# Kernel optimization log

Hardware: AMD Instinct MI355X
Metric: run time of the kernel (lower is better)

The kernel has to match this reference:

```python
"""One inference step (DEPTH layers) of a hybrid decoder with parallel head groups.

Per layer (pre-RMSNorm, plain residual adds):
  x = x + 1/2 * SwiGLU_1(RMSNorm(x))                         (macaron half-step FFN)
  h = RMSNorm(x); P = h @ w_in, columns split into
      [q (2H*Dh) | k (2H*Dh) | v (H*2Dh) | u (512) | g (512)]
  head group A: differential attention, H=4 heads, each with two softmax maps
      (q1,k1),(q2,k2) of dim Dh=64 and a value of width 2*Dh, causal, with a T5
      relative-position bias (32 log buckets, one table shared by all layers),
      out = (softmax1 - lambda*softmax2) V, per-head RMSNorm, scaled (1-lambda_init)
  head group B: chunked gMLP spatial gating, 4 channel groups of 128:
      u = gelu(u), v = RMSNorm_group(gelu(g)), s = u * (tril(W_s) v + b) within
      128-position chunks
  x = x + concat(A, B) @ w_out
  x = x + 1/2 * SwiGLU_2(RMSNorm(x))
Final RMSNorm.

Inputs:
  x_prompt (BATCH, SEQ, D_MODEL), positions 0..SEQ-1
  x_sample (DEC_BATCH, DEC_SEQ, D_MODEL), positions PAST_LEN..PAST_LEN+DEC_SEQ-1
  cache_k  (DEPTH, N_POOL, PAGE_SIZE, 2*N_HEADS_A, HEAD_DIM)   paged keys (both maps)
  cache_v  (DEPTH, N_POOL, PAGE_SIZE, N_HEADS_A, 2*HEAD_DIM)   paged values
  page_table (DEC_BATCH, PAST_LEN // PAGE_SIZE) int32
  weights (see setup_inputs)
Returns the tuple
  (y_prompt      (BATCH, SEQ, D_MODEL),
   y_sample      (DEC_BATCH, DEC_SEQ, D_MODEL),
   k_prompt      (DEPTH, BATCH, SEQ, 2*N_HEADS_A, HEAD_DIM),
   v_prompt      (DEPTH, BATCH, SEQ, N_HEADS_A, 2*HEAD_DIM),
   k_sample      (DEPTH, DEC_BATCH, DEC_SEQ, 2*N_HEADS_A, HEAD_DIM),
   v_sample      (DEPTH, DEC_BATCH, DEC_SEQ, N_HEADS_A, 2*HEAD_DIM),
   gmlp_v_sample (DEPTH, DEC_BATCH, DEC_SEQ, GMLP_WIDTH))
"""
import math
import jax, jax.numpy as jnp
from jax import lax

D_MODEL = 1024
BATCH = 2
SEQ = 8192
DEPTH = 1
DEC_BATCH = 32
DEC_SEQ = 8
PAST_LEN = 8192
PAGE_SIZE = 128

ATTN_WIDTH = D_MODEL // 2
HEAD_DIM = 64
N_HEADS_A = ATTN_WIDTH // (2 * HEAD_DIM)
N_MAPS = 2 * N_HEADS_A
GMLP_WIDTH = D_MODEL - ATTN_WIDTH
N_GROUPS_B = 4
GROUP_B = GMLP_WIDTH // N_GROUPS_B
CHUNK = 128
IN_WIDTH = 3 * ATTN_WIDTH + 2 * GMLP_WIDTH
D_FF = 2816
N_BUCKETS = 32
MAX_DISTANCE = 128
Q_BLOCK = 128
EPS = 1e-6
NEG = -1e30


def rmsnorm(x, g):
    xf = x.astype(jnp.float32)
    y = xf * lax.rsqrt(jnp.mean(xf * xf, axis=-1, keepdims=True) + EPS)
    return (y * g.astype(jnp.float32)).astype(x.dtype)


def swiglu(h, w_gu, w_down):
    gate, up = jnp.split(h @ w_gu, 2, axis=-1)
    return (jax.nn.silu(gate) * up) @ w_down


def rel_bucket(d):
    n = jnp.maximum(d, 0)
    max_exact = N_BUCKETS // 2
    nf = jnp.maximum(n, 1).astype(jnp.float32)
    large = max_exact + (jnp.log(nf / max_exact) / math.log(MAX_DISTANCE / max_exact)
                         * (N_BUCKETS - max_exact)).astype(jnp.int32)
    large = jnp.minimum(large, N_BUCKETS - 1)
    return jnp.where(n < max_exact, n, large)


def diff_attend(q, k, v, q_pos, k_pos, rel_table, lam):
    d = q_pos[:, None] - k_pos[None, :]
    bias = jnp.moveaxis(rel_table.astype(jnp.float32)[rel_bucket(d)], -1, 0)
    logits = jnp.einsum('bqmd,bkmd->bmqk', q.astype(jnp.float32), k.astype(jnp.float32))
    logits = logits * (HEAD_DIM ** -0.5) + bias
    logits = jnp.where(d >= 0, logits, NEG)
    p = jax.nn.softmax(logits, axis=-1)
    b, _, tq, tk = p.shape
    p = p.reshape(b, N_HEADS_A, 2, tq, tk)
    a = p[:, :, 0] - lam * p[:, :, 1]
    return jnp.einsum('bhqk,bkhe->bqhe', a.astype(v.dtype), v)


def chunk_spatial(v, w_s, b_s):
    b, t, _ = v.shape
    n_chunks = -(-t // CHUNK)
    pad = n_chunks * CHUNK - t
    vp = jnp.pad(v, ((0, 0), (0, pad), (0, 0))).reshape(b, n_chunks, CHUNK, N_GROUPS_B, GROUP_B)
    w = w_s * jnp.tril(jnp.ones((CHUNK, CHUNK), w_s.dtype))
    s = jnp.einsum('gij,bcjgd->bcigd', w, vp) + b_s.T[None, None, :, :, None]
    return s.reshape(b, n_chunks * CHUNK, GMLP_WIDTH)[:, :t]


def layer_forward(x, attend, lam, lam_init, nf1, wf1gu, wf1d, nm, w_in, subln, gnorm,
                  w_s, b_s, w_out, nf2, wf2gu, wf2d):
    b, t, _ = x.shape
    x = x + 0.5 * swiglu(rmsnorm(x, nf1), wf1gu, wf1d)
    h = rmsnorm(x, nm)
    q, k, v, u_pre, g_pre = jnp.split(
        h @ w_in, [ATTN_WIDTH, 2 * ATTN_WIDTH, 3 * ATTN_WIDTH, 3 * ATTN_WIDTH + GMLP_WIDTH], axis=-1)
    q = q.reshape(b, t, N_MAPS, HEAD_DIM)
    k = k.reshape(b, t, N_MAPS, HEAD_DIM)
    v = v.reshape(b, t, N_HEADS_A, 2 * HEAD_DIM)
    o = attend(q, k, v, lam)
    o = (rmsnorm(o, subln) * (1.0 - lam_init)).reshape(b, t, ATTN_WIDTH)
    u = jax.nn.gelu(u_pre)
    gv = rmsnorm(jax.nn.gelu(g_pre).reshape(b, t, N_GROUPS_B, GROUP_B),
                 gnorm.reshape(N_GROUPS_B, GROUP_B)).reshape(b, t, GMLP_WIDTH)
    s = u * chunk_spatial(gv, w_s, b_s)
    x = x + jnp.concatenate([o, s], axis=-1) @ w_out
    x = x + 0.5 * swiglu(rmsnorm(x, nf2), wf2gu, wf2d)
    return x, k, v, gv


def setup_inputs(seed: int = 0) -> dict:
    key = jax.random.key(seed)
    ks = jax.random.split(key, 26)
    f32 = jnp.float32
    n_pages = PAST_LEN // PAGE_SIZE
    n_used = DEC_BATCH * n_pages
    n_pool = (n_used * 5) // 4
    nrm = lambda k, shape, s: jax.random.normal(k, shape, f32) * s
    gain = lambda k, shape: 1.0 + 0.02 * jax.random.normal(k, shape, f32)
    page_table = jax.random.permutation(ks[0], n_pool)[:n_used].reshape(DEC_BATCH, n_pages).astype(jnp.int32)
    return {
        "x_prompt": nrm(ks[1], (BATCH, SEQ, D_MODEL), 1.0),
        "x_sample": nrm(ks[2], (DEC_BATCH, DEC_SEQ, D_MODEL), 1.0),
        "cache_k": nrm(ks[3], (DEPTH, n_pool, PAGE_SIZE, N_MAPS, HEAD_DIM), 1.0),
        "cache_v": nrm(ks[4], (DEPTH, n_pool, PAGE_SIZE, N_HEADS_A, 2 * HEAD_DIM), 1.0),
        "page_table": page_table,
        "rel_table": nrm(ks[5], (N_BUCKETS, N_MAPS), 0.5),
        "norm_ffn1": gain(ks[6], (DEPTH, D_MODEL)),
        "w_ffn1_gu": nrm(ks[7], (DEPTH, D_MODEL, 2 * D_FF), D_MODEL ** -0.5),
        "w_ffn1_down": nrm(ks[8], (DEPTH, D_FF, D_MODEL), D_FF ** -0.5),
        "norm_mix": gain(ks[9], (DEPTH, D_MODEL)),
        "w_in": nrm(ks[10], (DEPTH, D_MODEL, IN_WIDTH), D_MODEL ** -0.5),
        "lambda_q1": nrm(ks[11], (DEPTH, HEAD_DIM), 0.1),
        "lambda_k1": nrm(ks[12], (DEPTH, HEAD_DIM), 0.1),
        "lambda_q2": nrm(ks[13], (DEPTH, HEAD_DIM), 0.1),
        "lambda_k2": nrm(ks[14], (DEPTH, HEAD_DIM), 0.1),
        "subln": gain(ks[15], (DEPTH, 2 * HEAD_DIM)),
        "gmlp_norm": gain(ks[16], (DEPTH, GMLP_WIDTH)),
        "w_spatial": nrm(ks[17], (DEPTH, N_GROUPS_B, CHUNK, CHUNK), CHUNK ** -0.5),
        "b_spatial": gain(ks[18], (DEPTH, N_GROUPS_B, CHUNK)),
        "w_out": nrm(ks[19], (DEPTH, D_MODEL, D_MODEL), D_MODEL ** -0.5),
        "norm_ffn2": gain(ks[20], (DEPTH, D_MODEL)),
        "w_ffn2_gu": nrm(ks[21], (DEPTH, D_MODEL, 2 * D_FF), D_MODEL ** -0.5),
        "w_ffn2_down": nrm(ks[22], (DEPTH, D_FF, D_MODEL), D_FF ** -0.5),
        "norm_final": gain(ks[23], (D_MODEL,)),
    }


def reference(x_prompt, x_sample, cache_k, cache_v, page_table, rel_table, norm_ffn1, w_ffn1_gu,
              w_ffn1_down, norm_mix, w_in, lambda_q1, lambda_k1, lambda_q2, lambda_k2, subln,
              gmlp_norm, w_spatial, b_spatial, w_out, norm_ffn2, w_ffn2_gu, w_ffn2_down, norm_final):
    bs = x_sample.shape[0]
    t_p = x_prompt.shape[1]
    t_s = x_sample.shape[1]
    n_pages = page_table.shape[1]
    past_len = n_pages * cache_k.shape[2]
    pos_p = jnp.arange(t_p, dtype=jnp.int32)
    pos_s = past_len + jnp.arange(t_s, dtype=jnp.int32)
    kpos_s = jnp.arange(past_len + t_s, dtype=jnp.int32)

    def attend_prompt(q, k, v, lam):
        b = q.shape[0]
        nb = t_p // Q_BLOCK
        qb = jnp.moveaxis(q.reshape(b, nb, Q_BLOCK, N_MAPS, HEAD_DIM), 1, 0)
        pb = pos_p.reshape(nb, Q_BLOCK)
        ob = lax.map(lambda a: diff_attend(a[0], k, v, a[1], pos_p, rel_table, lam), (qb, pb))
        return jnp.moveaxis(ob, 0, 1).reshape(b, t_p, N_HEADS_A, 2 * HEAD_DIM)

    xp, xs = x_prompt, x_sample
    kp_l, vp_l, ks_l, vs_l, gs_l = [], [], [], [], []
    for l in range(DEPTH):
        lam_init = 0.8 - 0.6 * math.exp(-0.3 * l)
        lam = (jnp.exp(jnp.sum(lambda_q1[l].astype(jnp.float32) * lambda_k1[l].astype(jnp.float32)))
               - jnp.exp(jnp.sum(lambda_q2[l].astype(jnp.float32) * lambda_k2[l].astype(jnp.float32)))
               + lam_init)
        ck, cv = cache_k[l], cache_v[l]

        def attend_sample(q, k, v, lam, ck=ck, cv=cv):
            k_past = ck[page_table].reshape(bs, past_len, N_MAPS, HEAD_DIM).astype(k.dtype)
            v_past = cv[page_table].reshape(bs, past_len, N_HEADS_A, 2 * HEAD_DIM).astype(v.dtype)
            k_all = jnp.concatenate([k_past, k], axis=1)
            v_all = jnp.concatenate([v_past, v], axis=1)
            return diff_attend(q, k_all, v_all, pos_s, kpos_s, rel_table, lam)

        w = (norm_ffn1[l], w_ffn1_gu[l], w_ffn1_down[l], norm_mix[l], w_in[l], subln[l],
             gmlp_norm[l], w_spatial[l], b_spatial[l], w_out[l], norm_ffn2[l], w_ffn2_gu[l],
             w_ffn2_down[l])
        xp, kp, vp, _ = layer_forward(xp, attend_prompt, lam, lam_init, *w)
        xs, kn, vn, gn = layer_forward(xs, attend_sample, lam, lam_init, *w)
        kp_l.append(kp)
        vp_l.append(vp)
        ks_l.append(kn)
        vs_l.append(vn)
        gs_l.append(gn)

    y_prompt = rmsnorm(xp, norm_final)
    y_sample = rmsnorm(xs, norm_final)
    k_prompt = jnp.stack(kp_l)
    v_prompt = jnp.stack(vp_l)
    k_sample = jnp.stack(ks_l)
    v_sample = jnp.stack(vs_l)
    gmlp_v_sample = jnp.stack(gs_l)
    return (y_prompt, y_sample, k_prompt, v_prompt, k_sample, v_sample, gmlp_v_sample)
```

## Files before the change

### kernel.hip

```cpp
#include <hip/hip_runtime.h>
#include <cstdio>
#include <cstdint>

#define LAS __attribute__((address_space(3)))
#define GAS __attribute__((address_space(1)))
typedef unsigned short bf16_t;
typedef short bf16x8 __attribute__((ext_vector_type(8)));
typedef short s16x4 __attribute__((ext_vector_type(4)));
typedef float f32x2 __attribute__((ext_vector_type(2)));
typedef float f32x4 __attribute__((ext_vector_type(4)));
typedef float f32x16 __attribute__((ext_vector_type(16)));
typedef unsigned u32x2 __attribute__((ext_vector_type(2)));
typedef unsigned u32x4 __attribute__((ext_vector_type(4)));

constexpr int DM = 1024, SEQ = 8192, MP = 16384, MS = 256, MT = 16640, DFF = 2816, NGU = 5632, NIN = 2560, AW = 512;
constexpr int NPAGES = 64, PAGE = 128;
constexpr float EPS = 1e-6f, LOG2E = 1.4426950408889634f, C2 = 0.125f * 1.4426950408889634f;
constexpr float LAM_INIT = 0.2f;
constexpr int NWAVES = 8;
#ifndef MK_N_LAUNCHES
#define MK_N_LAUNCHES 1
#endif
constexpr int N_LAUNCHES = MK_N_LAUNCHES;
constexpr int PER_PHASE = 10;

constexpr size_t O_Y = 0, O_KP = (size_t)MT * DM, O_VP = O_KP + (size_t)MP * AW, O_KS = O_VP + (size_t)MP * AW, O_VS = O_KS + (size_t)MS * AW, O_GS = O_VS + (size_t)MS * AW, O_END = O_GS + (size_t)MS * AW;

constexpr size_t MiB = 1u << 20;
constexpr size_t WS_CTL = 0, CTL_ZERO_BYTES = 1 * MiB;
constexpr size_t WS_WGU1 = 2 * MiB, WS_WD1 = 13 * MiB, WS_WIN = 19 * MiB, WS_WOUT = 24 * MiB, WS_WGU2 = 26 * MiB, WS_WD2 = 37 * MiB;
constexpr size_t WS_WTRIL = 43 * MiB, WS_BTAB = 43 * MiB + 256 * 1024, WS_SSQ = 44 * MiB, WS_SPART = 46 * MiB;
constexpr size_t WS_XB = 64 * MiB, WS_Q = 100 * MiB, WS_K = 120 * MiB, WS_V = 140 * MiB, WS_U = 160 * MiB, WS_GV = 180 * MiB, WS_MIX = 200 * MiB;
constexpr size_t WS_X1 = 240 * MiB, WS_H = 320 * MiB, WS_END = 416 * MiB;
constexpr int CW_TMO = 0, CW_BAR = 4096;
constexpr int SPART_F = 16 + 16 + 16 * 128;

constexpr int RING_BYTES = 131072;
constexpr int LDSCTL_OFF = RING_BYTES, MISC_OFF = LDSCTL_OFF + 320;
constexpr int RSTAB_OFF = RING_BYTES + 512;
constexpr int GX_OFF = RSTAB_OFF + 6144;
constexpr int LDS_BYTES = 147456;
static_assert(GX_OFF + 8192 <= LDS_BYTES, "LDS map");

__device__ __forceinline__ unsigned cvt_pk_bf16(float lo, float hi) { unsigned r; asm("v_cvt_pk_bf16_f32 %0, %1, %2" : "=v"(r) : "v"(lo), "v"(hi)); return r; }
__device__ __forceinline__ float bf2f(bf16_t v) { return __uint_as_float((unsigned)v << 16); }
__device__ __forceinline__ float silu_f(float x) { return x * __builtin_amdgcn_rcpf(1.f + __builtin_amdgcn_exp2f(-x * LOG2E)); }
__device__ __forceinline__ float gelu_f(float x) { const float z2 = x * (1.5957691216f + 0.0713548163f * x * x); return x * __builtin_amdgcn_rcpf(1.f + __builtin_amdgcn_exp2f(-z2 * LOG2E)); }
__device__ __forceinline__ float wave_sum(float v) {
#pragma unroll
    for (int o = 1; o < 64; o <<= 1) v += __shfl_xor(v, o);
    return v;
}
#define LDS_WAIT() asm volatile("s_waitcnt lgkmcnt(0)" ::: "memory")
#define VM_WAIT() asm volatile("s_waitcnt vmcnt(0)" ::: "memory")

namespace pg8 {
constexpr int BM = 256, BK = 64, HALF = 128, HTB = HALF * BK * 2, STAGE_BYTES = 8 * HTB, NXCD = 8, WGM = 8;
__host__ __device__ __forceinline__ int lds_byte(int r, int c) { const int st = (r >> 4) * 2 + (c >> 5), rr = r & 15, cc = c & 31, ob = rr * 64 + cc * 2; return st * 1024 + (ob ^ (((ob >> 9) & 1) << 5)); }
__host__ __device__ __forceinline__ void stage_rc(int b, int& R, int& C) { const int st = b / 1024, sb = b % 1024, swz = sb ^ (((sb >> 9) & 1) << 5); R = (st >> 1) * 16 + swz / 64; C = (st & 1) * 32 + (swz % 64) / 2; }
__host__ __device__ __forceinline__ int perm32(int rho) { const int n = rho >> 4, i = rho & 15; return 8 * (i >> 2) + 4 * n + (i & 3); }

struct Unit { int pm, pn, idx; };
struct Gemm { const bf16_t* A; const bf16_t* Bt; int M, N, K; };

struct StaticOrder {
    int nM, nN, nwg, G, c;
    __host__ __device__ void init(int M, int N, int G_, int c_) { nM = M / BM; nN = N / BM; nwg = nM * nN; G = G_; c = c_; }
    __host__ __device__ bool next(int i, Unit& u) const {
        const long L = (long)i * G + c; if (L >= nwg) return false;
        int wgid = (int)L; { const int q = nwg / NXCD, r = nwg % NXCD, xcd = wgid % NXCD, off = wgid / NXCD; wgid = (xcd < r ? xcd * (q + 1) : r * (q + 1) + (xcd - r) * q) + off; }
        const int nig = WGM * nN, gid = wgid / nig, fm = gid * WGM, gsz = (nM - fm) < WGM ? (nM - fm) : WGM;
        u.pm = fm + ((wgid % nig) % gsz); u.pn = (wgid % nig) / gsz; u.idx = i; return true;
    }
    __device__ __forceinline__ void a_ready(const Unit&) const {}
    __device__ __forceinline__ void done(const Unit&) const {}
};

struct EpiSwiGLU {
    static constexpr bool PERM = true, AFTER_DRAIN = false;
    bf16_t* H; const LAS float* rstab;
    __device__ __forceinline__ void operator()(const f32x4 (&acc)[2][2][4][2], const Unit& u, int wr, int wc, int fr, int fq) const {
        const int col0 = u.pn * 128 + wc * 32 + 8 * fq;
#pragma unroll
        for (int ai = 0; ai < 2; ++ai)
#pragma unroll
            for (int m = 0; m < 4; ++m) {
                const int rin = ai * HALF + wr * 64 + m * 16 + fr; const float rs = rstab[u.idx * 256 + rin];
                float h[8];
#pragma unroll
                for (int n = 0; n < 2; ++n)
#pragma unroll
                    for (int j = 0; j < 4; ++j) h[n * 4 + j] = silu_f(acc[ai][0][m][n][j] * rs) * (acc[ai][1][m][n][j] * rs);
                u32x4 w; w.x = cvt_pk_bf16(h[0], h[1]); w.y = cvt_pk_bf16(h[2], h[3]); w.z = cvt_pk_bf16(h[4], h[5]); w.w = cvt_pk_bf16(h[6], h[7]);
                *(u32x4*)(H + (size_t)(u.pm * BM + rin) * DFF + col0) = w;
            }
    }
};
struct EpiResid {
    static constexpr bool PERM = true, AFTER_DRAIN = false;
    const float* xold; float* xnew; bf16_t* xb; float* ssq; float alpha;
    __device__ __forceinline__ void operator()(const f32x4 (&acc)[2][2][4][2], const Unit& u, int wr, int wc, int fr, int fq) const {
        const int col0 = u.pn * BM + wc * 32 + 8 * fq;
#pragma unroll
        for (int ai = 0; ai < 2; ++ai)
#pragma unroll
            for (int m = 0; m < 4; ++m) {
                const int row = u.pm * BM + ai * HALF + wr * 64 + m * 16 + fr; const size_t off = (size_t)row * DM + col0; float ss = 0.f;
#pragma unroll
                for (int bj = 0; bj < 2; ++bj) {
                    const f32x4 o0 = *(const f32x4*)(xold + off + bj * HALF), o1 = *(const f32x4*)(xold + off + bj * HALF + 4);
                    const f32x4 n0 = o0 + acc[ai][bj][m][0] * alpha, n1 = o1 + acc[ai][bj][m][1] * alpha;
                    *(f32x4*)(xnew + off + bj * HALF) = n0; *(f32x4*)(xnew + off + bj * HALF + 4) = n1;
                    ss += (n0[0] * n0[0] + n0[1] * n0[1]) + (n0[2] * n0[2] + n0[3] * n0[3]) + (n1[0] * n1[0] + n1[1] * n1[1]) + (n1[2] * n1[2] + n1[3] * n1[3]);
                    u32x4 w; w.x = cvt_pk_bf16(n0[0], n0[1]); w.y = cvt_pk_bf16(n0[2], n0[3]); w.z = cvt_pk_bf16(n1[0], n1[1]); w.w = cvt_pk_bf16(n1[2], n1[3]);
                    *(u32x4*)(xb + off + bj * HALF) = w;
                }
                ss += __shfl_xor(ss, 16); ss += __shfl_xor(ss, 32);
                if (fq == 0) ssq[(size_t)row * 16 + u.pn * 4 + wc] = ss;
                asm volatile("" ::: "memory");
            }
    }
};
struct EpiWin {
    static constexpr bool PERM = true, AFTER_DRAIN = false;
    bf16_t *Qb, *Kb, *Vb, *Ub, *GVb; float* out; const float* gnorm; const LAS float* rstab; LAS float* gx;
    __device__ __forceinline__ void operator()(const f32x4 (&acc)[2][2][4][2], const Unit& u, int wr, int wc, int fr, int fq) const {
        const int kind = u.pn >> 1;
        const int cbase = (u.pn & 1) * 256 + wc * 32 + 8 * fq;
        if (kind == 4) {
#pragma unroll
            for (int ai = 0; ai < 2; ++ai)
#pragma unroll
                for (int m = 0; m < 4; ++m) {
                    const int rin = ai * HALF + wr * 64 + m * 16 + fr; const float rs = rstab[u.idx * 256 + rin];
#pragma unroll
                    for (int bj = 0; bj < 2; ++bj) {
                        float ss = 0.f;
#pragma unroll
                        for (int n = 0; n < 2; ++n)
#pragma unroll
                            for (int j = 0; j < 4; ++j) { const float g = gelu_f(acc[ai][bj][m][n][j] * rs); ss += g * g; }
                        ss += __shfl_xor(ss, 16); ss += __shfl_xor(ss, 32);
                        if (fq == 0) gx[(rin * 2 + bj) * 4 + wc] = ss;
                    }
                }
            asm volatile("s_waitcnt lgkmcnt(0)\n\ts_barrier" ::: "memory");
        }
#pragma unroll
        for (int ai = 0; ai < 2; ++ai)
#pragma unroll
            for (int m = 0; m < 4; ++m) {
                const int rin = ai * HALF + wr * 64 + m * 16 + fr; const int row = u.pm * BM + rin; const float rs = rstab[u.idx * 256 + rin];
#pragma unroll
                for (int bj = 0; bj < 2; ++bj) {
                    const int col = cbase + bj * HALF;
                    f32x4 v0 = acc[ai][bj][m][0] * rs, v1 = acc[ai][bj][m][1] * rs;
                    bf16_t* dst;
                    if (kind == 0) { v0 = v0 * C2; v1 = v1 * C2; dst = Qb; }
                    else if (kind == 1 || kind == 2) {
                        dst = (kind == 1) ? Kb : Vb;
                        float* o = out + ((row < MP) ? ((kind == 1 ? O_KP : O_VP) + (size_t)row * AW) : ((kind == 1 ? O_KS : O_VS) + (size_t)(row - MP) * AW)) + col;
                        *(f32x4*)o = v0; *(f32x4*)(o + 4) = v1;
                    } else if (kind == 3) {
#pragma unroll
                        for (int j = 0; j < 4; ++j) { v0[j] = gelu_f(v0[j]); v1[j] = gelu_f(v1[j]); }
                        dst = Ub;
                    } else {
                        const LAS f32x4* gp = (const LAS f32x4*)(gx + (rin * 2 + bj) * 4); const f32x4 p = *gp;
                        const float rg = __builtin_amdgcn_rsqf(((p[0] + p[1]) + (p[2] + p[3])) * (1.f / 128.f) + EPS);
                        const f32x4 g0 = *(const f32x4*)(gnorm + col), g1 = *(const f32x4*)(gnorm + col + 4);
#pragma unroll
                        for (int j = 0; j < 4; ++j) { v0[j] = gelu_f(v0[j]) * rg * g0[j]; v1[j] = gelu_f(v1[j]) * rg * g1[j]; }
                        dst = GVb;
                        if (row >= MP) { float* o = out + O_GS + (size_t)(row - MP) * AW + col; *(f32x4*)o = v0; *(f32x4*)(o + 4) = v1; }
                    }
                    u32x4 w; w.x = cvt_pk_bf16(v0[0], v0[1]); w.y = cvt_pk_bf16(v0[2], v0[3]); w.z = cvt_pk_bf16(v1[0], v1[1]); w.w = cvt_pk_bf16(v1[2], v1[3]);
                    *(u32x4*)(dst + (size_t)row * AW + col) = w;
                }
                asm volatile("" ::: "memory");
            }
    }
};

template <class Epi, class Sched, bool ALIGN_EPI = false, bool SP2 = true>
__device__ __forceinline__ void gemm_phase(LAS unsigned char* lds, const Gemm g, const Sched& S, const Epi& E) {
    const int tid = threadIdx.x, wid = __builtin_amdgcn_readfirstlane(tid >> 6), lane = tid & 63, wr = wid >> 2, wc = wid & 3, fr = lane & 15, fq = lane >> 4;
    const int K = g.K, nt = K / BK;
    unsigned voffA[2], voffB[2];
#pragma unroll
    for (int i = 0; i < 2; ++i) { int R, C; stage_rc(tid * 16 + i * 8192, R, C); const int Rb = Epi::PERM ? ((R & ~31) + perm32(R & 31)) : R;
        voffA[i] = (unsigned)(R * K + C) * 2u; voffB[i] = (unsigned)(Rb * K + C) * 2u; }
    const size_t kstep = (size_t)(BK * 2);
    const size_t hstep = (size_t)HALF * K * 2;
    const size_t tstep = 2 * hstep;
    const unsigned ldsw = (unsigned)wid * 1024u;
    const int aoff = lds_byte(wr * 64 + fr, fq * 8), boff = lds_byte(wc * 32 + fr, fq * 8);
#define PG8_SA(b, h) (((b) * 2 + (h)) * HTB)
#define PG8_SB(b, h) ((4 + (b) * 2 + (h)) * HTB)
#define PG8_STAGE(bufoff, gbase, voff) do { _Pragma("unroll") for (int _i = 0; _i < 2; ++_i) \
        __builtin_amdgcn_global_load_lds((const unsigned*)((const char*)(gbase) + (voff)[_i]), (LAS unsigned*)(lds + (bufoff) + ldsw + _i * 8192), 16, 0, 0); } while (0)
#define PG8_LDA(dst, b, h) do { _Pragma("unroll") for (int m = 0; m < 4; ++m) _Pragma("unroll") for (int k = 0; k < 2; ++k) dst[m][k] = *(const LAS bf16x8*)(lds + PG8_SA(b, h) + aoff + m * 2048 + k * 1024); } while (0)
#define PG8_LDB(dst, b, h) do { _Pragma("unroll") for (int n = 0; n < 2; ++n) _Pragma("unroll") for (int k = 0; k < 2; ++k) dst[n][k] = *(const LAS bf16x8*)(lds + PG8_SB(b, h) + boff + n * 2048 + k * 1024); } while (0)
#define PG8_MMA(ai, bj, At, Bt) do { __builtin_amdgcn_s_setprio(1); _Pragma("unroll") for (int m = 0; m < 4; ++m) _Pragma("unroll") for (int n = 0; n < 2; ++n) _Pragma("unroll") for (int k = 0; k < 2; ++k) \
        acc[ai][bj][m][n] = __builtin_amdgcn_mfma_f32_16x16x32_bf16(Bt[n][k], At[m][k], acc[ai][bj][m][n], 0, 0, 0); __builtin_amdgcn_s_setprio(0); } while (0)
#define PG8_WAIT_V(n) asm volatile("s_waitcnt vmcnt(" #n ")" ::: "memory")
#define PG8_WAIT_L(n) asm volatile("s_waitcnt lgkmcnt(" #n ")" ::: "memory")
#define PG8_BAR __builtin_amdgcn_s_barrier()
#define PG8_SCHED __builtin_amdgcn_sched_barrier(0)
    Unit cur, nxt; int ui = 0;
    if (!S.next(0, cur)) return;
    f32x4 acc[2][2][4][2];
#pragma unroll
    for (int a = 0; a < 2; ++a)
#pragma unroll
        for (int b = 0; b < 2; ++b)
#pragma unroll
            for (int m = 0; m < 4; ++m)
#pragma unroll
                for (int n = 0; n < 2; ++n) acc[a][b][m][n] = (f32x4){0.f, 0.f, 0.f, 0.f};
    bf16x8 At[4][2], B0[2][2], B1[2][2];
    const char* cA = (const char*)g.A + (size_t)cur.pm * tstep; const char* cB = (const char*)g.Bt + (size_t)cur.pn * tstep;
    S.a_ready(cur);
    PG8_STAGE(PG8_SB(0, 0), cB, voffB); PG8_STAGE(PG8_SB(0, 1), cB + hstep, voffB); PG8_STAGE(PG8_SA(0, 0), cA, voffA); PG8_STAGE(PG8_SA(0, 1), cA + hstep, voffA);
    if (wr == 1) PG8_BAR;
    PG8_WAIT_V(2); PG8_BAR;
    PG8_STAGE(PG8_SB(1, 0), cB + kstep, voffB); PG8_STAGE(PG8_SA(1, 0), cA + kstep, voffA); PG8_STAGE(PG8_SB(1, 1), cB + hstep + kstep, voffB);
    PG8_WAIT_V(6); PG8_BAR;
    for (;;) {
        const bool has_next = S.next(ui + 1, nxt);
        const char* nA = has_next ? (const char*)g.A + (size_t)nxt.pm * tstep : cA; const char* nB = has_next ? (const char*)g.Bt + (size_t)nxt.pn * tstep : cB;
        for (int t = 0; t < nt; t += 2) {
            const bool last = (t == nt - 2);
            const char* a1 = cA + (size_t)(t + 1) * kstep;
            const char* a2 = last ? nA : cA + (size_t)(t + 2) * kstep; const char* b2 = last ? nB : cB + (size_t)(t + 2) * kstep;
            const char* a3 = a2 + kstep; const char* b3 = b2 + kstep;
            if (last && has_next) S.a_ready(nxt);
            PG8_LDB(B0, 0, 0); PG8_LDB(B1, 0, 1); PG8_SCHED; PG8_LDA(At, 0, 0); PG8_STAGE(PG8_SA(1, 1), a1 + hstep, voffA);
            PG8_WAIT_V(8); PG8_WAIT_L(0); PG8_BAR; PG8_MMA(0, 0, At, B0); PG8_MMA(0, 1, At, B1); PG8_BAR; PG8_SCHED;
            PG8_LDA(At, 0, 1); PG8_STAGE(PG8_SB(0, 0), b2, voffB); PG8_STAGE(PG8_SB(0, 1), b2 + hstep, voffB); PG8_STAGE(PG8_SA(0, 0), a2, voffA);
            PG8_WAIT_V(8); PG8_WAIT_L(0); PG8_BAR; PG8_MMA(1, 0, At, B0); PG8_MMA(1, 1, At, B1); PG8_BAR; PG8_SCHED;
            PG8_LDB(B0, 1, 0); PG8_LDB(B1, 1, 1); PG8_SCHED; PG8_LDA(At, 1, 0); PG8_STAGE(PG8_SA(0, 1), a2 + hstep, voffA);
            PG8_WAIT_V(8); PG8_WAIT_L(0); PG8_BAR; PG8_MMA(0, 0, At, B0); PG8_MMA(0, 1, At, B1); PG8_BAR; PG8_SCHED;
            PG8_LDA(At, 1, 1); PG8_STAGE(PG8_SB(1, 0), b3, voffB); PG8_STAGE(PG8_SB(1, 1), b3 + hstep, voffB); PG8_STAGE(PG8_SA(1, 0), a3, voffA);
            PG8_WAIT_V(8); PG8_WAIT_L(0); PG8_BAR; PG8_MMA(1, 0, At, B0); PG8_MMA(1, 1, At, B1); PG8_BAR; PG8_SCHED;
        }
        if constexpr (ALIGN_EPI) { if (wr == 0) PG8_BAR; }
        E(acc, cur, wr, wc, fr, fq); S.done(cur);
        if (!has_next) break;
#pragma unroll
        for (int a = 0; a < 2; ++a)
#pragma unroll
            for (int b = 0; b < 2; ++b)
#pragma unroll
                for (int m = 0; m < 4; ++m)
#pragma unroll
                    for (int n = 0; n < 2; ++n) acc[a][b][m][n] = (f32x4){0.f, 0.f, 0.f, 0.f};
        cur = nxt; cA = nA; cB = nB; ++ui;
        if constexpr (ALIGN_EPI) { if (wr == 1) PG8_BAR; }
    }
    PG8_WAIT_V(0);
    if constexpr (!ALIGN_EPI) { if (wr == 0) PG8_BAR; }
    PG8_BAR;
#undef PG8_SA
#undef PG8_SB
#undef PG8_STAGE
#undef PG8_LDA
#undef PG8_LDB
#undef PG8_MMA
#undef PG8_WAIT_V
#undef PG8_WAIT_L
#undef PG8_BAR
#undef PG8_SCHED
}
}

#define XB_TMO      128
#define XB_XCNT(j)  (256  + 64 * (j))
#define XB_XSUB(j)  (1280 + 64 * (j))
#define XB_XGEN(j)  (2304 + 64 * (j))
#define XB_TOP      3328
#define XB_TOPGEN   3392
#define XCD_BAR_WORDS 3456
#define XB_SPIN_CAP (1u << 18)
__device__ __forceinline__ unsigned xb_ld(unsigned* p)              { return __hip_atomic_load(p, __ATOMIC_RELAXED, __HIP_MEMORY_SCOPE_AGENT); }
__device__ __forceinline__ unsigned xb_add(unsigned* p, unsigned v) { return __hip_atomic_fetch_add(p, v, __ATOMIC_RELAXED, __HIP_MEMORY_SCOPE_AGENT); }
__device__ __forceinline__ unsigned xb_xcc_id() { return (unsigned)__builtin_amdgcn_s_getreg((3 << 11) | 20) & 0xFu; }
#define XB_SPIN(cond, bar) do { unsigned _sp = 0; while (cond) { __builtin_amdgcn_s_sleep(1); \
    if ((++_sp & 255u) == 0u) { if (xb_ld(&(bar)[XB_TMO])) break; if (_sp > XB_SPIN_CAP) { atomicAdd(&(bar)[XB_TMO], 1u); break; } } } } while (0)
struct XcdBarrier { unsigned* bar; unsigned x; volatile LAS unsigned* st; };
__device__ __forceinline__ XcdBarrier xcd_barrier_post(unsigned* bar, volatile LAS unsigned* st) {
    XcdBarrier b; b.bar = bar; b.x = xb_xcc_id(); b.st = st;
    if (threadIdx.x == 0) (void)xb_add(&bar[XB_XCNT(b.x)], 1u);
    return b;
}
__device__ __forceinline__ void xcd_barrier_complete(unsigned* bar, unsigned x, unsigned& nloc, unsigned& nx) {
    const unsigned G = gridDim.x * gridDim.y * gridDim.z;
    unsigned sum, cnt, mine, sp = 0u;
    for (;;) {
        sum = 0u; cnt = 0u; mine = 0u;
#pragma unroll
        for (unsigned j = 0; j < 16; ++j) { const unsigned c = xb_ld(&bar[XB_XCNT(j)]); sum += c; cnt += (c > 0u) ? 1u : 0u; mine = (j == x) ? c : mine; }
        if (sum == G) break;
        __builtin_amdgcn_s_sleep(1);
        if ((++sp & 255u) == 0u) { if (xb_ld(&bar[XB_TMO])) break; if (sp > XB_SPIN_CAP) { atomicAdd(&bar[XB_TMO], 1u); break; } }
    }
    nloc = mine > 0u ? mine : 1u; nx = cnt > 0u ? cnt : 1u;
}
__device__ __forceinline__ void xcd_barrier(const XcdBarrier& b) {
    asm volatile("s_waitcnt vmcnt(0)" ::: "memory");
    __syncthreads();
    if (threadIdx.x == 0) {
        unsigned* bar = b.bar;
        __builtin_amdgcn_s_waitcnt(0);
        unsigned nloc = b.st[0], nx = b.st[1];
        if (nloc == 0u) { xcd_barrier_complete(bar, b.x, nloc, nx); b.st[0] = nloc; b.st[1] = nx; }
        const unsigned old = xb_add(&bar[XB_XSUB(b.x)], 1u);
        const unsigned gen = old / nloc;
        if (old + 1u == (gen + 1u) * nloc) {
            __builtin_amdgcn_fence(__ATOMIC_RELEASE, "agent");
            asm volatile("s_waitcnt vmcnt(0)" ::: "memory");
            const unsigned og = xb_add(&bar[XB_TOP], 1u);
            const unsigned tg = og / nx;
            if (og + 1u == (tg + 1u) * nx) xb_add(&bar[XB_TOPGEN], 1u);
            else XB_SPIN(xb_ld(&bar[XB_TOPGEN]) == tg, bar);
            __builtin_amdgcn_fence(__ATOMIC_ACQUIRE, "agent");
            xb_add(&bar[XB_XGEN(b.x)], 1u);
            asm volatile("s_waitcnt vmcnt(0)" ::: "memory");
        } else {
            XB_SPIN(xb_ld(&bar[XB_XGEN(b.x)]) == gen, bar);
            __builtin_amdgcn_fence(__ATOMIC_ACQUIRE, "agent");
            asm volatile("s_waitcnt vmcnt(0)" ::: "memory");
        }
    }
    __syncthreads();
}

struct Args { const float* in[24]; const int* page_table; float* out; unsigned char* ws; int ph_lo, ph_hi, li, pad; };
enum { I_XP = 0, I_XS, I_CK, I_CV, I_PT, I_REL, I_NF1, I_WGU1, I_WD1, I_NM, I_WIN, I_LQ1, I_LK1, I_LQ2, I_LK2, I_SUBLN, I_GNORM, I_WS, I_BS, I_WOUT, I_NF2, I_WGU2, I_WD2, I_NFIN };

struct Frame {
    LAS unsigned char* lds; volatile LAS unsigned* MISC; unsigned* ctl;
    int tid, lane, wave, vcu, G;
    unsigned char* ws; float* out;
};

__device__ __forceinline__ void p0_transpose_item(const float* W, int K, int N, bf16_t* WT, int drow0, int k0, int n0, const float* gain, LAS float* scr, int lane) {
#pragma unroll 8
    for (int i = 0; i < 32; ++i) { const int kk = 2 * i + (lane >> 5); float v = W[(size_t)(k0 + kk) * N + n0 + (lane & 31)]; if (gain) v *= gain[k0 + kk]; scr[kk * 33 + (lane & 31)] = v; }
    LDS_WAIT(); asm volatile("" ::: "memory");
    const int c = lane & 7;
#pragma unroll
    for (int j = 0; j < 4; ++j) { const int n = (lane >> 3) + 8 * j; const LAS float* s = scr + (8 * c) * 33 + n;
        u32x4 o; o.x = cvt_pk_bf16(s[0 * 33], s[1 * 33]); o.y = cvt_pk_bf16(s[2 * 33], s[3 * 33]); o.z = cvt_pk_bf16(s[4 * 33], s[5 * 33]); o.w = cvt_pk_bf16(s[6 * 33], s[7 * 33]);
        *(u32x4*)(WT + (size_t)(drow0 + n) * K + k0 + 8 * c) = o; }
    LDS_WAIT(); asm volatile("" ::: "memory");
}
__device__ __forceinline__ int gu_drow(int n0) { return (n0 < DFF) ? ((n0 >> 7) * 256 + (n0 & 127)) : (((n0 - DFF) >> 7) * 256 + 128 + ((n0 - DFF) & 127)); }

__device__ __forceinline__ void p0_prologue(Frame& F, const Args& a) {
    LAS float* scr = (LAS float*)(F.lds + F.wave * 16384);
    const int gw = F.vcu * NWAVES + F.wave, NGW = F.G * NWAVES;
    constexpr int I_GU = (DM / 64) * (NGU / 32), I_DN = (DFF / 64) * (DM / 32), I_IN = (DM / 64) * (NIN / 32), I_OUT = (DM / 64) * (DM / 32);
    constexpr int NITEMS = 2 * I_GU + 2 * I_DN + I_IN + I_OUT;
    for (int it = gw; it < NITEMS; it += NGW) {
        int r = it;
        if (r < I_GU) { const int nb = NGU / 32, k0 = 64 * (r / nb), n0 = 32 * (r % nb); p0_transpose_item(a.in[I_WGU1], DM, NGU, (bf16_t*)(F.ws + WS_WGU1), gu_drow(n0), k0, n0, a.in[I_NF1], scr, F.lane); continue; } r -= I_GU;
        if (r < I_GU) { const int nb = NGU / 32, k0 = 64 * (r / nb), n0 = 32 * (r % nb); p0_transpose_item(a.in[I_WGU2], DM, NGU, (bf16_t*)(F.ws + WS_WGU2), gu_drow(n0), k0, n0, a.in[I_NF2], scr, F.lane); continue; } r -= I_GU;
        if (r < I_DN) { const int nb = DM / 32, k0 = 64 * (r / nb), n0 = 32 * (r % nb); p0_transpose_item(a.in[I_WD1], DFF, DM, (bf16_t*)(F.ws + WS_WD1), n0, k0, n0, nullptr, scr, F.lane); continue; } r -= I_DN;
        if (r < I_DN) { const int nb = DM / 32, k0 = 64 * (r / nb), n0 = 32 * (r % nb); p0_transpose_item(a.in[I_WD2], DFF, DM, (bf16_t*)(F.ws + WS_WD2), n0, k0, n0, nullptr, scr, F.lane); continue; } r -= I_DN;
        if (r < I_IN) { const int nb = NIN / 32, k0 = 64 * (r / nb), n0 = 32 * (r % nb); p0_transpose_item(a.in[I_WIN], DM, NIN, (bf16_t*)(F.ws + WS_WIN), n0, k0, n0, a.in[I_NM], scr, F.lane); continue; } r -= I_IN;
        { const int nb = DM / 32, k0 = 64 * (r / nb), n0 = 32 * (r % nb); p0_transpose_item(a.in[I_WOUT], DM, DM, (bf16_t*)(F.ws + WS_WOUT), n0, k0, n0, nullptr, scr, F.lane); }
    }
    bf16_t* XB = (bf16_t*)(F.ws + WS_XB); float* SSQ = (float*)(F.ws + WS_SSQ);
    for (int m = gw; m < MT; m += NGW) {
        const float* xrow = (m < MP) ? a.in[I_XP] + (size_t)m * DM : a.in[I_XS] + (size_t)(m - MP) * DM;
        const f32x4* xr = (const f32x4*)xrow + F.lane; f32x4 v[4]; float s = 0.f;
#pragma unroll
        for (int j = 0; j < 4; ++j) { v[j] = xr[64 * j]; s += (v[j].x * v[j].x + v[j].y * v[j].y) + (v[j].z * v[j].z + v[j].w * v[j].w); }
        s = wave_sum(s);
        u32x2* o8 = (u32x2*)(XB + (size_t)m * DM) + F.lane;
#pragma unroll
        for (int j = 0; j < 4; ++j) { u32x2 w; w.x = cvt_pk_bf16(v[j].x, v[j].y); w.y = cvt_pk_bf16(v[j].z, v[j].w); o8[64 * j] = w; }
        if (F.lane < 16) SSQ[(size_t)m * 16 + F.lane] = (F.lane == 0) ? s : 0.f;
    }
    const int gt = F.vcu * 512 + F.tid, NGT = F.G * 512;
    bf16_t* WT = (bf16_t*)(F.ws + WS_WTRIL);
    for (int e = gt; e < 4 * 128 * 128; e += NGT) { const int i = (e >> 7) & 127, j = e & 127; const float w = (j <= i) ? a.in[I_WS][e] : 0.f; WT[e] = (bf16_t)(cvt_pk_bf16(w, 0.f) & 0xffffu); }
    float* BT = (float*)(F.ws + WS_BTAB);
    for (int e = gt; e < 8 * 128; e += NGT) { const int m = e >> 7, d = e & 127; int bk;
        if (d < 16) bk = d; else { bk = 16 + (int)(__logf((float)d * (1.f / 16.f)) / 2.0794415416798357f * 16.f); if (bk > 31) bk = 31; }
        BT[e] = a.in[I_REL][bk * 8 + m] * LOG2E; }
}

template <class Sched> __device__ __forceinline__ void rstab_fill(Frame& F, const Sched& S) {
    LAS float* rstab = (LAS float*)(F.lds + RSTAB_OFF); const float* SSQ = (const float*)(F.ws + WS_SSQ);
    pg8::Unit u;
    for (int i = 0; i < 6 && S.next(i, u); ++i) {
        if ((i & 1) == (F.tid >> 8)) { const int r = F.tid & 255; const f32x4* p = (const f32x4*)(SSQ + (size_t)(u.pm * 256 + r) * 16);
            const f32x4 a = p[0], b = p[1], c = p[2], d = p[3]; const f32x4 s = (a + b) + (c + d);
            rstab[i * 256 + r] = __builtin_amdgcn_rsqf(((s[0] + s[1]) + (s[2] + s[3])) * (1.f / DM) + EPS); }
    }
    __syncthreads();
}

__device__ __forceinline__ void mini_gemm_resid(Frame& F, const bf16_t* A, const bf16_t* Bt, int K, const float* xold, int xoff, float* xnew, bf16_t* xb, float alpha) {
    LAS float* red = (LAS float*)F.lds;
    LAS float* ssr = (LAS float*)(F.lds + 32768);
    float* SSQ = (float*)(F.ws + WS_SSQ);
    const int fr = F.lane & 15, fq = F.lane >> 4, kw = K / 8;
    for (int t = F.vcu; t < 256; t += F.G) {
        const int rb = t >> 4, cb = t & 15;
        f32x4 acc[4];
#pragma unroll
        for (int n = 0; n < 4; ++n) acc[n] = (f32x4){0.f, 0.f, 0.f, 0.f};
        const bf16_t* ap = A + (size_t)(MP + 16 * rb + fr) * K + F.wave * kw + 8 * fq;
        const bf16_t* bp = Bt + (size_t)(64 * cb + fr) * K + F.wave * kw + 8 * fq;
        for (int s = 0; s < kw; s += 32) {
            const bf16x8 af = *(const bf16x8*)(ap + s);
#pragma unroll
            for (int n = 0; n < 4; ++n) { const bf16x8 bf = *(const bf16x8*)(bp + (size_t)16 * n * K + s); acc[n] = __builtin_amdgcn_mfma_f32_16x16x32_bf16(bf, af, acc[n], 0, 0, 0); }
        }
#pragma unroll
        for (int n = 0; n < 4; ++n) *(LAS f32x4*)(red + (F.wave * 64 + F.lane) * 16 + n * 4) = acc[n];
        __syncthreads();
        const int e = 2 * F.wave;
        f32x2 sum = (f32x2){0.f, 0.f};
#pragma unroll
        for (int w = 0; w < 8; ++w) { const f32x2 p = *(const LAS f32x2*)(red + (w * 64 + F.lane) * 16 + e); sum += p; }
        const int row = MP + 16 * rb + fr, col = 64 * cb + 16 * (e >> 2) + 4 * fq + (e & 3);
        const size_t off = (size_t)row * DM + col;
        const f32x2 xo = *(const f32x2*)(xold + off - (size_t)xoff * DM); const f32x2 xn = xo + sum * alpha;
        *(f32x2*)(xnew + off) = xn; *(unsigned*)(xb + off) = cvt_pk_bf16(xn[0], xn[1]);
        float ss = xn[0] * xn[0] + xn[1] * xn[1]; ss += __shfl_xor(ss, 16); ss += __shfl_xor(ss, 32);
        if (fq == 0) ssr[F.wave * 16 + fr] = ss;
        __syncthreads();
        if (F.tid < 16) { float s = 0.f;
#pragma unroll
            for (int w = 0; w < 8; ++w) s += ssr[w * 16 + F.tid];
            SSQ[(size_t)(MP + 16 * rb + F.tid) * 16 + cb] = s; }
        __syncthreads();
    }
}

namespace att {
typedef LAS const char* lds_cptr;
typedef short v4i16_t __attribute__((ext_vector_type(4)));
__device__ __forceinline__ int crow(int r, int hi) { return (r & 3) + 8 * (r >> 2) + 4 * hi; }
__device__ __forceinline__ void glds16(const void* gsrc, unsigned lds_dst) { unsigned keep;
    asm volatile("s_mov_b32 %0, m0\n\ts_mov_b32 m0, %2\n\ts_nop 0\n\tglobal_load_lds_dwordx4 %1, off\n\ts_mov_b32 m0, %0" : "=&s"(keep) : "v"(gsrc), "s"(lds_dst) : "memory"); }
__device__ __forceinline__ s16x4 vtr(lds_cptr p) { return __builtin_bit_cast(s16x4, __builtin_amdgcn_ds_read_tr16_b64_v4i16((LAS v4i16_t*)p)); }
#define MX3(a, b, c) __builtin_fmaxf(__builtin_fmaxf((a), (b)), (c))
__device__ __forceinline__ float rowmax32(const f32x16& p0, const f32x16& p1) {
    float a = MX3(p0[0], p0[1], p1[0]), b = MX3(p0[2], p0[3], p1[1]); a = MX3(a, p1[2], p1[3]);
#pragma unroll
    for (int r = 4; r < 16; r += 4) { a = MX3(a, p0[r], p0[r + 1]); b = MX3(b, p0[r + 2], p0[r + 3]); a = MX3(a, p1[r], p1[r + 1]); b = MX3(b, p1[r + 2], p1[r + 3]); }
    const float m = __builtin_fmaxf(a, b);
    return __builtin_fmaxf(m, __shfl_xor(m, 32));
}
#define WAIT_BAR(N) asm volatile("s_waitcnt vmcnt(" #N ") lgkmcnt(0)\n\ts_barrier" ::: "memory")
constexpr int BUFB = 32768, NBUF = 3;
constexpr int L_WSF = 98304, L_LINV = 98304 + 2048, L_BTAB = 98304 + 4096, L_MISC = 98304 + 8192;
constexpr float THR = 6.0f;

__device__ __forceinline__ void attn_unit(int b, int h, int qb, const bf16_t* Qb, const bf16_t* Kb, const bf16_t* Vb, bf16_t* MIX, const float* subln, float lam, LAS unsigned char* lds) {
    const int tid = threadIdx.x, lane = tid & 63, r32 = lane & 31, hi = lane >> 5; const int wid = __builtin_amdgcn_readfirstlane(tid >> 6);
    const int mi = wid >> 2, sub = wid & 3;
    const int q0 = qb * 128, qw = q0 + 32 * sub, NT = (q0 + 128) / 64;
    const size_t rowbase = (size_t)b * SEQ;
    const unsigned lds0 = (unsigned)(uintptr_t)lds;
    const bf16_t* ksrc0 = Kb + (rowbase + lane) * AW + (2 * h) * 64 + wid * 8;
    const bf16_t* ksrc1 = ksrc0 + 64;
    const bf16_t* vsrc0 = Vb + (rowbase + 16 * (wid & 3) + (lane >> 2)) * AW + h * 128 + (wid >> 2) * 32 + (lane & 3) * 8;
    const bf16_t* vsrc1 = vsrc0 + 64;
#define DMA_TILE(t, boff) do { const size_t go_ = (size_t)(t) * 64 * AW; const unsigned bo_ = lds0 + (boff) + wid * 1024; \
        glds16(ksrc0 + go_, (unsigned)__builtin_amdgcn_readfirstlane(bo_)); glds16(ksrc1 + go_, (unsigned)__builtin_amdgcn_readfirstlane(bo_ + 8192)); \
        glds16(vsrc0 + go_, (unsigned)__builtin_amdgcn_readfirstlane(bo_ + 16384)); glds16(vsrc1 + go_, (unsigned)__builtin_amdgcn_readfirstlane(bo_ + 16384 + 8192)); } while (0)
    VM_WAIT();
    DMA_TILE(0, 0); DMA_TILE(1, BUFB);
    bf16x8 qr[4];
    { const bf16_t* Qw = Qb + (rowbase + qw + r32) * AW + (2 * h + mi) * 64 + hi * 8;
#pragma unroll
      for (int d0 = 0; d0 < 4; ++d0) qr[d0] = *(const bf16x8*)(Qw + d0 * 16); }
    LAS float* wsf = (LAS float*)(lds + L_WSF) + wid * 64;
    const LAS float* bt = (const LAS float*)(lds + L_BTAB) + (2 * h + mi) * 128;
    const float b31 = bt[127];
    float mhat = -INFINITY, l_reg = 0.f;
    f32x16 o[4];
#pragma unroll
    for (int d = 0; d < 4; ++d) o[d] = f32x16{};
    const lds_cptr kp0 = (lds_cptr)lds + mi * 8192 + hi * 1024 + r32 * 16;
    const lds_cptr vp0 = (lds_cptr)lds + 16384 + ((lane >> 4) & 1) * 32 + (lane & 3) * 8 + (4 * hi + ((lane & 15) >> 2)) * 64;
    int sl = 0, sl2 = 2 * BUFB;
#pragma unroll 1
    for (int t = 0; t < NT; ++t) {
        if (t + 1 < NT) WAIT_BAR(4); else WAIT_BAR(0);
        if (t + 2 < NT) DMA_TILE(t + 2, sl2);
        const int k0 = 64 * t;
        if (k0 <= qw + 31) {
            f32x16 p0 = f32x16{}, p1 = f32x16{};
#pragma unroll
            for (int d0 = 0; d0 < 4; ++d0) {
                const bf16x8 k0f = *(const LAS bf16x8*)(kp0 + sl + d0 * 2048), k1f = *(const LAS bf16x8*)(kp0 + sl + d0 * 2048 + 512);
                p0 = __builtin_amdgcn_mfma_f32_32x32x16_bf16(k0f, qr[d0], p0, 0, 0, 0); p1 = __builtin_amdgcn_mfma_f32_32x32x16_bf16(k1f, qr[d0], p1, 0, 0, 0);
            }
            float cadd = b31;
            if (k0 + 63 > qw - 113) {
                cadd = 0.f; const int dq = qw + r32 - k0 - 4 * hi;
#pragma unroll
                for (int r = 0; r < 16; ++r) { const int d0_ = dq - ((r & 3) + 8 * (r >> 2)), d1_ = d0_ - 32;
                    p0[r] = (d0_ < 0) ? -INFINITY : p0[r] + bt[d0_ > 127 ? 127 : d0_];
                    p1[r] = (d1_ < 0) ? -INFINITY : p1[r] + bt[d1_ > 127 ? 127 : d1_]; }
            }
            const float rm = rowmax32(p0, p1) + cadd;
            if (__any(rm > mhat + THR)) {
                const float mnew = __builtin_fmaxf(mhat, rm); const float f = __builtin_amdgcn_exp2f(mhat - mnew); mhat = mnew; l_reg *= f;
                if (hi == 0) wsf[r32] = f;
                LDS_WAIT();
#pragma unroll
                for (int r = 0; r < 16; ++r) { const float fr_ = wsf[crow(r, hi)];
#pragma unroll
                    for (int d = 0; d < 4; ++d) o[d][r] *= fr_; }
            }
            const float nm = cadd - mhat; float sacc = 0.f;
#pragma unroll
            for (int r = 0; r < 16; ++r) { p0[r] = __builtin_amdgcn_exp2f(p0[r] + nm); p1[r] = __builtin_amdgcn_exp2f(p1[r] + nm); sacc += p0[r] + p1[r]; }
            l_reg += sacc;
            u32x4 pw[4];
#pragma unroll
            for (int j = 0; j < 4; ++j) { pw[0][j] = cvt_pk_bf16(p0[2 * j], p0[2 * j + 1]); pw[1][j] = cvt_pk_bf16(p0[8 + 2 * j], p0[8 + 2 * j + 1]);
                                          pw[2][j] = cvt_pk_bf16(p1[2 * j], p1[2 * j + 1]); pw[3][j] = cvt_pk_bf16(p1[8 + 2 * j], p1[8 + 2 * j + 1]); }
#pragma unroll
            for (int ks = 0; ks < 4; ++ks)
#pragma unroll
                for (int d = 0; d < 4; ++d) {
                    const s16x4 lo = vtr(vp0 + sl + d * 4096 + ks * 1024), hh = vtr(vp0 + sl + d * 4096 + ks * 1024 + 512);
                    const bf16x8 vf = (bf16x8){lo[0], lo[1], lo[2], lo[3], hh[0], hh[1], hh[2], hh[3]};
                    o[d] = __builtin_amdgcn_mfma_f32_32x32x16_bf16(__builtin_bit_cast(bf16x8, pw[ks]), vf, o[d], 0, 0, 0);
                }
        }
        sl = (sl == 2 * BUFB) ? 0 : sl + BUFB; sl2 = (sl2 == 2 * BUFB) ? 0 : sl2 + BUFB;
    }
    l_reg += __shfl_xor(l_reg, 32);
    WAIT_BAR(0);
    LAS float* linv = (LAS float*)(lds + L_LINV);
    if (hi == 0) linv[(mi * 4 + sub) * 32 + r32] = l_reg;
    LAS float* stg = (LAS float*)lds + sub * 4096;
    if (mi == 1) {
#pragma unroll
        for (int r = 0; r < 16; ++r)
#pragma unroll
            for (int d = 0; d < 4; ++d) stg[crow(r, hi) * 128 + d * 32 + r32] = o[d][r];
    }
    WAIT_BAR(0);
    if (mi == 0) {
        float sg[4];
#pragma unroll
        for (int d = 0; d < 4; ++d) sg[d] = subln[d * 32 + r32] * (1.f - LAM_INIT);
        bf16_t* dst = MIX + (rowbase + qw) * DM + h * 128 + r32;
#pragma unroll
        for (int r = 0; r < 16; ++r) { const int row = crow(r, hi);
            const float a = __builtin_amdgcn_rcpf(linv[sub * 32 + row]), bq = lam * __builtin_amdgcn_rcpf(linv[(4 + sub) * 32 + row]);
            float v[4]; float ss = 0.f;
#pragma unroll
            for (int d = 0; d < 4; ++d) { v[d] = o[d][r] * a - bq * stg[row * 128 + d * 32 + r32]; ss += v[d] * v[d]; }
            ss += __shfl_xor(ss, 1); ss += __shfl_xor(ss, 2); ss += __shfl_xor(ss, 4); ss += __shfl_xor(ss, 8); ss += __shfl_xor(ss, 16);
            const float sc = __builtin_amdgcn_rsqf(ss * (1.f / 128.f) + EPS);
#pragma unroll
            for (int d = 0; d < 4; ++d) dst[(size_t)row * DM + d * 32] = (bf16_t)(cvt_pk_bf16(v[d] * sc * sg[d], 0.f) & 0xffffu);
        }
    }
    WAIT_BAR(0);
#undef DMA_TILE
}

__device__ __forceinline__ void spatial_unit(int c, int g, const bf16_t* GVb, const bf16_t* Ub, const bf16_t* WT, const float* bs, bf16_t* MIX, LAS unsigned char* lds) {
    const int tid = threadIdx.x, lane = tid & 63, r32 = lane & 31, hi = lane >> 5; const int wid = __builtin_amdgcn_readfirstlane(tid >> 6);
    const int ib = wid & 3, chh = wid >> 2;
    const unsigned lds0 = (unsigned)(uintptr_t)lds;
    const size_t row0 = (size_t)c * 128;
    VM_WAIT();
#pragma unroll
    for (int j = 0; j < 4; ++j) { const int p = wid + 8 * j, jt = p >> 4, db = (p >> 2) & 3, kg = p & 3;
        const bf16_t* src = GVb + (row0 + 64 * jt + 16 * kg + (lane >> 2)) * AW + g * 128 + db * 32 + (lane & 3) * 8;
        glds16(src, (unsigned)__builtin_amdgcn_readfirstlane(lds0 + jt * 16384 + (db * 4 + kg) * 1024)); }
    f32x16 o[2]; o[0] = f32x16{}; o[1] = f32x16{};
    const bf16_t* wrow = WT + ((size_t)g * 128 + 32 * ib + r32) * 128 + 4 * hi;
    WAIT_BAR(0);
    const lds_cptr vp0 = (lds_cptr)lds + ((lane >> 4) & 1) * 32 + (lane & 3) * 8 + (4 * hi + ((lane & 15) >> 2)) * 64;
#pragma unroll 1
    for (int ks = 0; ks < 2 * ib + 2; ++ks) {
        const u32x2 a0 = *(const u32x2*)(wrow + 16 * ks), a1 = *(const u32x2*)(wrow + 16 * ks + 8);
        const u32x4 aw = (u32x4){a0.x, a0.y, a1.x, a1.y};
        const int jt = ks >> 2, kk = ks & 3;
#pragma unroll
        for (int d = 0; d < 2; ++d) { const int db = 2 * chh + d;
            const s16x4 lo = vtr(vp0 + jt * 16384 + db * 4096 + kk * 1024), hh = vtr(vp0 + jt * 16384 + db * 4096 + kk * 1024 + 512);
            const bf16x8 vf = (bf16x8){lo[0], lo[1], lo[2], lo[3], hh[0], hh[1], hh[2], hh[3]};
            o[d] = __builtin_amdgcn_mfma_f32_32x32x16_bf16(__builtin_bit_cast(bf16x8, aw), vf, o[d], 0, 0, 0); }
    }
#pragma unroll
    for (int r = 0; r < 16; ++r) { const int i = 32 * ib + crow(r, hi); const float bi = bs[g * 128 + i];
#pragma unroll
        for (int d = 0; d < 2; ++d) { const int ch = g * 128 + (2 * chh + d) * 32 + r32;
            const float uu = bf2f(Ub[(row0 + i) * AW + ch]);
            MIX[(row0 + i) * DM + 512 + ch] = (bf16_t)(cvt_pk_bf16(uu * (o[d][r] + bi), 0.f) & 0xffffu); } }
    WAIT_BAR(0);
}

__device__ __forceinline__ void sample_stream_unit(int b, int h, int half, const float* ck, const float* cv, const int* pt, const bf16_t* Qb, float* spart, LAS unsigned char* lds) {
    const int tid = threadIdx.x, lane = tid & 63, fr = lane & 15, fq = lane >> 4; const int wid = __builtin_amdgcn_readfirstlane(tid >> 6);
    LAS float* P = (LAS float*)(lds + wid * 4096);
    LAS float* Fv = P + 512;
    const LAS float* btl = (const LAS float*)(lds + L_BTAB);
    LAS float* part = (LAS float*)(lds + 32768);
    bf16x8 qf[2][2];
#pragma unroll
    for (int mi = 0; mi < 2; ++mi)
#pragma unroll
        for (int kk = 0; kk < 2; ++kk) { bf16x8 z = (bf16x8){0, 0, 0, 0, 0, 0, 0, 0};
            if (fr < 8) z = *(const bf16x8*)(Qb + (size_t)(MP + b * 8 + fr) * AW + (2 * h + mi) * 64 + 32 * kk + 8 * fq);
            qf[mi][kk] = z; }
    float m[2] = {-INFINITY, -INFINITY}, ls[2] = {0.f, 0.f};
    f32x2 o[16];
#pragma unroll
    for (int i = 0; i < 16; ++i) o[i] = (f32x2){0.f, 0.f};
#pragma unroll 1
    for (int pg = 0; pg < 4; ++pg) {
        const int pgi = half * 32 + wid * 4 + pg; const int pid = __builtin_amdgcn_readfirstlane(pt[b * NPAGES + pgi]);
#pragma unroll 1
        for (int bt_ = 0; bt_ < 4; ++bt_) {
            const size_t krow0 = (size_t)pid * PAGE + bt_ * 32; const int kpos0 = pgi * PAGE + bt_ * 32;
            f32x4 kr[2][2][2][2];
#pragma unroll
            for (int kb = 0; kb < 2; ++kb)
#pragma unroll
                for (int mi = 0; mi < 2; ++mi)
#pragma unroll
                    for (int kk = 0; kk < 2; ++kk) { const f32x4* p = (const f32x4*)(ck + (krow0 + 16 * kb + fr) * AW + (2 * h + mi) * 64 + 32 * kk + 8 * fq); kr[kb][mi][kk][0] = p[0]; kr[kb][mi][kk][1] = p[1]; }
            f32x2 vv[16];
#pragma unroll
            for (int k = 0; k < 16; ++k) vv[k] = *(const f32x2*)(cv + (krow0 + k) * AW + h * 128 + 2 * lane);
            f32x4 s[2][2];
#pragma unroll
            for (int kb = 0; kb < 2; ++kb)
#pragma unroll
                for (int mi = 0; mi < 2; ++mi) { f32x4 a = (f32x4){0.f, 0.f, 0.f, 0.f};
#pragma unroll
                    for (int kk = 0; kk < 2; ++kk) { const f32x4 x = kr[kb][mi][kk][0], y = kr[kb][mi][kk][1];
                        u32x4 w; w.x = cvt_pk_bf16(x[0], x[1]); w.y = cvt_pk_bf16(x[2], x[3]); w.z = cvt_pk_bf16(y[0], y[1]); w.w = cvt_pk_bf16(y[2], y[3]);
                        a = __builtin_amdgcn_mfma_f32_16x16x32_bf16(__builtin_bit_cast(bf16x8, w), qf[mi][kk], a, 0, 0, 0); }
                    s[kb][mi] = a; }
#pragma unroll
            for (int mi = 0; mi < 2; ++mi) { const LAS float* bt = btl + (2 * h + mi) * 128;
                if (kpos0 > 8048) {
#pragma unroll
                    for (int kb = 0; kb < 2; ++kb)
#pragma unroll
                        for (int j = 0; j < 4; ++j) { int d = SEQ + fr - (kpos0 + 16 * kb + 4 * fq + j); d = d > 127 ? 127 : d; s[kb][mi][j] += bt[d]; }
                } else { const float b31 = bt[127]; s[0][mi] += b31; s[1][mi] += b31; }
            }
            float fsc[2];
#pragma unroll
            for (int mi = 0; mi < 2; ++mi) {
                float bm = __builtin_fmaxf(MX3(s[0][mi][0], s[0][mi][1], s[0][mi][2]), MX3(s[0][mi][3], s[1][mi][0], s[1][mi][1])); bm = MX3(bm, s[1][mi][2], s[1][mi][3]);
                bm = __builtin_fmaxf(bm, __shfl_xor(bm, 16)); bm = __builtin_fmaxf(bm, __shfl_xor(bm, 32));
                const float mnew = __builtin_fmaxf(m[mi], bm); fsc[mi] = __builtin_amdgcn_exp2f(m[mi] - mnew); m[mi] = mnew; ls[mi] *= fsc[mi];
#pragma unroll
                for (int kb = 0; kb < 2; ++kb)
#pragma unroll
                    for (int j = 0; j < 4; ++j) { const float p = __builtin_amdgcn_exp2f(s[kb][mi][j] - mnew); ls[mi] += p; if (fr < 8) P[(16 * kb + 4 * fq + j) * 16 + mi * 8 + fr] = p; }
                if (fr < 8 && fq == 0) Fv[mi * 8 + fr] = fsc[mi];
            }
            LDS_WAIT(); asm volatile("" ::: "memory");
            { const LAS f32x4* fp = (const LAS f32x4*)Fv; const f32x4 f0 = fp[0], f1 = fp[1], f2 = fp[2], f3 = fp[3];
#pragma unroll
              for (int j = 0; j < 4; ++j) { o[j] *= f0[j]; o[4 + j] *= f1[j]; o[8 + j] *= f2[j]; o[12 + j] *= f3[j]; } }
            f32x2 vw[16];
#pragma unroll
            for (int k = 0; k < 16; ++k) vw[k] = *(const f32x2*)(cv + (krow0 + 16 + k) * AW + h * 128 + 2 * lane);
#pragma unroll
            for (int k = 0; k < 16; ++k) { const LAS f32x4* pp = (const LAS f32x4*)(P + k * 16); const f32x4 p0 = pp[0], p1 = pp[1], p2 = pp[2], p3 = pp[3];
#pragma unroll
                for (int j = 0; j < 4; ++j) { o[j] += vv[k] * p0[j]; o[4 + j] += vv[k] * p1[j]; o[8 + j] += vv[k] * p2[j]; o[12 + j] += vv[k] * p3[j]; } }
#pragma unroll
            for (int k = 0; k < 16; ++k) { const LAS f32x4* pp = (const LAS f32x4*)(P + (16 + k) * 16); const f32x4 p0 = pp[0], p1 = pp[1], p2 = pp[2], p3 = pp[3];
#pragma unroll
                for (int j = 0; j < 4; ++j) { o[j] += vw[k] * p0[j]; o[4 + j] += vw[k] * p1[j]; o[8 + j] += vw[k] * p2[j]; o[12 + j] += vw[k] * p3[j]; } }
            LDS_WAIT(); asm volatile("" ::: "memory");
        }
    }
#pragma unroll
    for (int mi = 0; mi < 2; ++mi) { float l = ls[mi]; l += __shfl_xor(l, 16); l += __shfl_xor(l, 32);
        if (fr < 8 && fq == 0) { part[wid * SPART_F + mi * 8 + fr] = m[mi]; part[wid * SPART_F + 16 + mi * 8 + fr] = l; } }
#pragma unroll
    for (int i = 0; i < 16; ++i) *(LAS f32x2*)(part + wid * SPART_F + 32 + i * 128 + 2 * lane) = o[i];
    __syncthreads();
    { const int d = tid & 127, qg = tid >> 7; float* dst = spart + (size_t)((b * 4 + h) * 2 + half) * SPART_F;
#pragma unroll
      for (int e = 0; e < 4; ++e) { const int qm = qg * 4 + e; float mx = -INFINITY;
#pragma unroll
          for (int w = 0; w < 8; ++w) mx = __builtin_fmaxf(mx, part[w * SPART_F + qm]);
          float a = 0.f, l = 0.f;
#pragma unroll
          for (int w = 0; w < 8; ++w) { const float f = __builtin_amdgcn_exp2f(part[w * SPART_F + qm] - mx); a += f * part[w * SPART_F + 32 + qm * 128 + d]; l += f * part[w * SPART_F + 16 + qm]; }
          dst[32 + qm * 128 + d] = a; if (d == 0) { dst[qm] = mx; dst[16 + qm] = l; } } }
    __syncthreads();
}

__device__ __forceinline__ void sample_combine(int b, int h, const float* spart, const bf16_t* Qb, const bf16_t* Kb, const bf16_t* Vb, bf16_t* MIX, const float* subln, float lam, LAS unsigned char* lds) {
    const int tid = threadIdx.x, lane = tid & 63;
    LAS float* SN = (LAS float*)lds;
    LAS float* W0 = SN + 128, *W1 = W0 + 16, *LI = W1 + 16, *PJ = LI + 16;
    const LAS float* btl = (const LAS float*)(lds + L_BTAB);
    const float* s0 = spart + (size_t)((b * 4 + h) * 2) * SPART_F; const float* s1 = s0 + SPART_F;
    if (tid < 128) { const int mi = tid >> 6, q = (tid >> 3) & 7, j = tid & 7; float s = -INFINITY;
        if (j <= q) { const bf16_t* qp = Qb + (size_t)(MP + b * 8 + q) * AW + (2 * h + mi) * 64; const bf16_t* kp = Kb + (size_t)(MP + b * 8 + j) * AW + (2 * h + mi) * 64; float a = 0.f;
            for (int d = 0; d < 64; ++d) a += bf2f(qp[d]) * bf2f(kp[d]);
            s = a + btl[(2 * h + mi) * 128 + (q - j)]; }
        SN[(mi * 8 + q) * 8 + j] = s; }
    __syncthreads();
    if (tid < 16) { const int qm = tid; float mx = __builtin_fmaxf(s0[qm], s1[qm]);
        for (int j = 0; j < 8; ++j) mx = __builtin_fmaxf(mx, SN[qm * 8 + j]);
        const float w0 = __builtin_amdgcn_exp2f(s0[qm] - mx), w1 = __builtin_amdgcn_exp2f(s1[qm] - mx); float l = w0 * s0[16 + qm] + w1 * s1[16 + qm];
        for (int j = 0; j < 8; ++j) { const float p = __builtin_amdgcn_exp2f(SN[qm * 8 + j] - mx); PJ[qm * 8 + j] = p; l += p; }
        W0[qm] = w0; W1[qm] = w1; LI[qm] = 1.f / l; }
    __syncthreads();
    { const int q = tid >> 6, d = 2 * lane; float v[2];
#pragma unroll
      for (int e = 0; e < 2; ++e) { float om[2];
#pragma unroll
          for (int mi = 0; mi < 2; ++mi) { const int qm = mi * 8 + q; float a = W0[qm] * s0[32 + qm * 128 + d + e] + W1[qm] * s1[32 + qm * 128 + d + e];
              for (int j = 0; j <= q; ++j) a += PJ[qm * 8 + j] * bf2f(Vb[(size_t)(MP + b * 8 + j) * AW + h * 128 + d + e]);
              om[mi] = a * LI[qm]; }
          v[e] = om[0] - lam * om[1]; }
      const float ss = wave_sum(v[0] * v[0] + v[1] * v[1]); const float sc = __builtin_amdgcn_rsqf(ss * (1.f / 128.f) + EPS) * (1.f - LAM_INIT);
      *(unsigned*)(MIX + (size_t)(MP + b * 8 + q) * DM + h * 128 + d) = cvt_pk_bf16(v[0] * sc * subln[d], v[1] * sc * subln[d + 1]); }
    __syncthreads();
}
#undef MX3
#undef WAIT_BAR
}

__global__ void __launch_bounds__(NWAVES * 64, 2) mega_fwd(Args args) {
    extern __shared__ __attribute__((aligned(16))) unsigned char lds_raw[];
    Frame F;
    F.lds = (LAS unsigned char*)lds_raw;
    F.MISC = (volatile LAS unsigned*)(F.lds + MISC_OFF);
    F.tid = threadIdx.x; F.lane = F.tid & 63; F.wave = __builtin_amdgcn_readfirstlane(F.tid >> 6);
    F.G = gridDim.x; { const int bx = blockIdx.x; F.vcu = (F.G % 8 == 0) ? (bx % 8) * (F.G / 8) + bx / 8 : bx; }
    F.ws = args.ws; F.out = args.out; F.ctl = (unsigned*)(args.ws + WS_CTL);
    for (int u = F.tid; u < (LDS_BYTES - LDSCTL_OFF) / 4; u += NWAVES * 64) ((LAS unsigned*)(F.lds + LDSCTL_OFF))[u] = 0u;
    __syncthreads();
    XcdBarrier bar; bar.bar = F.ctl + CW_BAR + args.li * XCD_BAR_WORDS; bar.x = 0; bar.st = nullptr;
    if (N_LAUNCHES != PER_PHASE) bar = xcd_barrier_post(F.ctl + CW_BAR + args.li * XCD_BAR_WORDS, F.MISC + 8);
#define GRID_BAR() do { if (N_LAUNCHES != PER_PHASE) xcd_barrier(bar); } while (0)
    const int lo = args.ph_lo, hi = args.ph_hi;
#define IN(k) (lo <= (k) && (k) < hi)
#define BOTH(k) (IN(k) && IN((k) + 1))
    bf16_t* XB = (bf16_t*)(F.ws + WS_XB); bf16_t* Hb = (bf16_t*)(F.ws + WS_H); bf16_t* MIXb = (bf16_t*)(F.ws + WS_MIX);
    bf16_t *Qb = (bf16_t*)(F.ws + WS_Q), *Kb = (bf16_t*)(F.ws + WS_K), *Vb = (bf16_t*)(F.ws + WS_V), *Ub = (bf16_t*)(F.ws + WS_U), *GVb = (bf16_t*)(F.ws + WS_GV);
    float* X1 = (float*)(F.ws + WS_X1); float* SSQ = (float*)(F.ws + WS_SSQ);
    const LAS float* rstab = (const LAS float*)(F.lds + RSTAB_OFF);

    if (IN(0)) { p0_prologue(F, args); if (BOTH(0)) GRID_BAR(); }
    if (IN(1)) {
        pg8::Gemm g{XB, (const bf16_t*)(F.ws + WS_WGU1), MT, NGU, DM}; pg8::StaticOrder S; S.init(MT, NGU, F.G, (int)blockIdx.x);
        rstab_fill(F, S);
        pg8::EpiSwiGLU E{Hb, rstab};
        pg8::gemm_phase<pg8::EpiSwiGLU, pg8::StaticOrder, true, true>(F.lds, g, S, E);
        if (BOTH(1)) GRID_BAR();
    }
    if (IN(2)) {
        pg8::Gemm g{Hb, (const bf16_t*)(F.ws + WS_WD1), MP, DM, DFF}; pg8::StaticOrder S; S.init(MP, DM, F.G, (int)blockIdx.x);
        pg8::EpiResid E{args.in[I_XP], X1, XB, SSQ, 0.5f};
        pg8::gemm_phase<pg8::EpiResid, pg8::StaticOrder, true, true>(F.lds, g, S, E);
        mini_gemm_resid(F, Hb, (const bf16_t*)(F.ws + WS_WD1), DFF, args.in[I_XS], MP, X1, XB, 0.5f);
        if (BOTH(2)) GRID_BAR();
    }
    if (IN(3)) {
        pg8::Gemm g{XB, (const bf16_t*)(F.ws + WS_WIN), MT, NIN, DM}; pg8::StaticOrder S; S.init(MT, NIN, F.G, (int)blockIdx.x);
        rstab_fill(F, S);
        pg8::EpiWin E{Qb, Kb, Vb, Ub, GVb, F.out, args.in[I_GNORM], rstab, (LAS float*)(F.lds + GX_OFF)};
        pg8::gemm_phase<pg8::EpiWin, pg8::StaticOrder, true, true>(F.lds, g, S, E);
        if (BOTH(3)) GRID_BAR();
    }
    if (IN(4)) {
        { const float* BT = (const float*)(F.ws + WS_BTAB); LAS float* btl = (LAS float*)(F.lds + att::L_BTAB); for (int e = F.tid; e < 1024; e += 512) btl[e] = BT[e]; }
        __syncthreads();
        for (int u = F.vcu; u < 256; u += F.G) att::sample_stream_unit(u >> 3, (u >> 1) & 3, u & 1, args.in[I_CK], args.in[I_CV], args.page_table, Qb, (float*)(F.ws + WS_SPART), F.lds);
        for (int u = F.vcu; u < 512; u += F.G) att::spatial_unit(u >> 2, u & 3, GVb, Ub, (const bf16_t*)(F.ws + WS_WTRIL), args.in[I_BS], MIXb, F.lds);
        for (int e = F.vcu * 512 + F.tid; e < MS * AW; e += F.G * 512) { const int r = e >> 9, ch = e & 511, g = ch >> 7, i = r & 7, bb = r >> 3; float a = args.in[I_BS][g * 128 + i];
            for (int j = 0; j <= i; ++j) a += args.in[I_WS][(g * 128 + i) * 128 + j] * F.out[O_GS + (size_t)(bb * 8 + j) * AW + ch];
            const float uu = bf2f(Ub[(size_t)(MP + r) * AW + ch]);
            MIXb[(size_t)(MP + r) * DM + 512 + ch] = (bf16_t)(cvt_pk_bf16(uu * a, 0.f) & 0xffffu); }
        if (BOTH(4)) GRID_BAR();
    }
    if (IN(5)) {
        float lam;
        { const float a = wave_sum(args.in[I_LQ1][F.lane] * args.in[I_LK1][F.lane]), c = wave_sum(args.in[I_LQ2][F.lane] * args.in[I_LK2][F.lane]); lam = __expf(a) - __expf(c) + LAM_INIT; }
        { const float* BT = (const float*)(F.ws + WS_BTAB); LAS float* btl = (LAS float*)(F.lds + att::L_BTAB); for (int e = F.tid; e < 1024; e += 512) btl[e] = BT[e]; }
        __syncthreads();
        for (int u = F.vcu; u < 128; u += F.G) att::sample_combine(u >> 2, u & 3, (const float*)(F.ws + WS_SPART), Qb, Kb, Vb, MIXb, args.in[I_SUBLN], lam, F.lds);
        for (int u = F.vcu; u < 256; u += F.G) { const int bh = u >> 5, s = u & 31;
            att::attn_unit(bh >> 2, bh & 3, 63 - s, Qb, Kb, Vb, MIXb, args.in[I_SUBLN], lam, F.lds);
            att::attn_unit(bh >> 2, bh & 3, s, Qb, Kb, Vb, MIXb, args.in[I_SUBLN], lam, F.lds); }
        if (BOTH(5)) GRID_BAR();
    }
    if (IN(6)) {
        pg8::Gemm g{MIXb, (const bf16_t*)(F.ws + WS_WOUT), MP, DM, DM}; pg8::StaticOrder S; S.init(MP, DM, F.G, (int)blockIdx.x);
        pg8::EpiResid E{X1, X1, XB, SSQ, 1.0f};
        pg8::gemm_phase<pg8::EpiResid, pg8::StaticOrder, true, true>(F.lds, g, S, E);
        mini_gemm_resid(F, MIXb, (const bf16_t*)(F.ws + WS_WOUT), DM, X1, 0, X1, XB, 1.0f);
        if (BOTH(6)) GRID_BAR();
    }
    if (IN(7)) {
        pg8::Gemm g{XB, (const bf16_t*)(F.ws + WS_WGU2), MT, NGU, DM}; pg8::StaticOrder S; S.init(MT, NGU, F.G, (int)blockIdx.x);
        rstab_fill(F, S);
        pg8::EpiSwiGLU E{Hb, rstab};
        pg8::gemm_phase<pg8::EpiSwiGLU, pg8::StaticOrder, true, true>(F.lds, g, S, E);
        if (BOTH(7)) GRID_BAR();
    }
    if (IN(8)) {
        pg8::Gemm g{Hb, (const bf16_t*)(F.ws + WS_WD2), MP, DM, DFF}; pg8::StaticOrder S; S.init(MP, DM, F.G, (int)blockIdx.x);
        pg8::EpiResid E{X1, F.out, XB, SSQ, 0.5f};
        pg8::gemm_phase<pg8::EpiResid, pg8::StaticOrder, true, true>(F.lds, g, S, E);
        mini_gemm_resid(F, Hb, (const bf16_t*)(F.ws + WS_WD2), DFF, X1, 0, F.out, XB, 0.5f);
        if (BOTH(8)) GRID_BAR();
    }
    if (IN(9)) {
        const unsigned bad = (N_LAUNCHES != PER_PHASE) ? __hip_atomic_load(F.ctl + CW_BAR + XB_TMO, __ATOMIC_RELAXED, __HIP_MEMORY_SCOPE_AGENT) : 0u;
        const int gw = F.vcu * NWAVES + F.wave, NGW = F.G * NWAVES; const float* gf = args.in[I_NFIN];
        const int ln9 = (int)__builtin_amdgcn_mbcnt_hi(~0u, __builtin_amdgcn_mbcnt_lo(~0u, 0u));
        for (int m = gw; m < MT; m += NGW) {
            const f32x4* p = (const f32x4*)(SSQ + (size_t)m * 16); const f32x4 s4 = (p[0] + p[1]) + (p[2] + p[3]);
            float rs = __builtin_amdgcn_rsqf(((s4[0] + s4[1]) + (s4[2] + s4[3])) * (1.f / DM) + EPS);
            if (bad) rs = __builtin_nanf("");
            f32x4* xr = (f32x4*)(F.out + (size_t)m * DM) + ln9;
#pragma unroll
            for (int j = 0; j < 4; ++j) { const f32x4 gg = ((const f32x4*)gf)[ln9 + 64 * j]; xr[64 * j] = xr[64 * j] * rs * gg; }
        }
    }
#undef IN
#undef BOTH
#undef GRID_BAR
}

extern "C" void kernel_launch(void* const* d_in, const int* in_sizes, int n_in, void* d_out, int out_size, void* d_ws, size_t ws_size, hipStream_t stream) {
    static int grid = 0;
    if (grid == 0) {
        if (n_in != 24 || (size_t)out_size != O_END || ws_size < WS_END) { fprintf(stderr, "kernel_launch: unexpected sizes (n_in %d out %d ws %zu)\n", n_in, out_size, ws_size); grid = -1; return; }
        int dev = 0, cus = 0, per_cu = 0;
        if (hipGetDevice(&dev) != hipSuccess || hipDeviceGetAttribute(&cus, hipDeviceAttributeMultiprocessorCount, dev) != hipSuccess) { grid = -1; return; }
        if (hipFuncSetAttribute((const void*)mega_fwd, hipFuncAttributeMaxDynamicSharedMemorySize, LDS_BYTES) != hipSuccess) { fprintf(stderr, "kernel_launch: hipFuncSetAttribute failed\n"); grid = -1; return; }
        if (hipOccupancyMaxActiveBlocksPerMultiprocessor(&per_cu, (const void*)mega_fwd, NWAVES * 64, LDS_BYTES) != hipSuccess || per_cu < 1) { fprintf(stderr, "kernel_launch: occupancy query reports %d\n", per_cu); }
        (void)hipGetLastError();
        grid = cus;
        if (grid != 256) { fprintf(stderr, "kernel_launch: built for 256 CUs, found %d\n", cus); grid = -1; return; }
    }
    if (grid < 0) return;
    if (hipMemsetAsync((char*)d_ws + WS_CTL, 0, CTL_ZERO_BYTES, stream) != hipSuccess) return;
    Args a{};
    for (int i = 0; i < 24; ++i) a.in[i] = (const float*)d_in[i];
    a.page_table = (const int*)d_in[I_PT]; a.out = (float*)d_out; a.ws = (unsigned char*)d_ws;
    if (N_LAUNCHES == 1) { a.ph_lo = 0; a.ph_hi = PER_PHASE; a.li = 0; hipLaunchKernelGGL(mega_fwd, dim3(grid), dim3(NWAVES * 64), LDS_BYTES, stream, a); }
    else { for (int li = 0; li < PER_PHASE; ++li) { a.ph_lo = li; a.ph_hi = li + 1; a.li = 0; hipLaunchKernelGGL(mega_fwd, dim3(grid), dim3(NWAVES * 64), LDS_BYTES, stream, a); } }
    const hipError_t le = hipPeekAtLastError();
    if (le != hipSuccess) fprintf(stderr, "kernel_launch: launch failed: %s\n", hipGetErrorName(le));
}
```

Baseline: 1.500 ms.

## Merge attention phases via per-group ticket queues and keep residual stream in bf16

Merges the sample-streaming, spatial-gating and prompt-attention phases into one phase driven by per-queue atomic tickets. A single sample_unit now covers paged-KV decode attention and gMLP gating, which removes a grid barrier and the split-KV partial combine. The residual stream is no longer kept in an fp32 X1 buffer: intermediate residual adds read and write the bf16 XB copy, which adds rounding error to the residual. Also vectorizes the weight-transpose loads, processes two rows per wave in the prologue, drops a VM wait, and rewrites LDS index math for the epilogues.

```diff
diff --git a/kernel.hip b/kernel.hip
--- a/kernel.hip
+++ b/kernel.hip
@@ -22,7 +22,7 @@
 #define MK_N_LAUNCHES 1
 #endif
 constexpr int N_LAUNCHES = MK_N_LAUNCHES;
-constexpr int PER_PHASE = 10;
+constexpr int PER_PHASE = 9;
 
 constexpr size_t O_Y = 0, O_KP = (size_t)MT * DM, O_VP = O_KP + (size_t)MP * AW, O_KS = O_VP + (size_t)MP * AW, O_VS = O_KS + (size_t)MS * AW, O_GS = O_VS + (size_t)MS * AW, O_END = O_GS + (size_t)MS * AW;
 
@@ -32,7 +32,7 @@
 constexpr size_t WS_WTRIL = 43 * MiB, WS_BTAB = 43 * MiB + 256 * 1024, WS_SSQ = 44 * MiB, WS_SPART = 46 * MiB;
 constexpr size_t WS_XB = 64 * MiB, WS_Q = 100 * MiB, WS_K = 120 * MiB, WS_V = 140 * MiB, WS_U = 160 * MiB, WS_GV = 180 * MiB, WS_MIX = 200 * MiB;
 constexpr size_t WS_X1 = 240 * MiB, WS_H = 320 * MiB, WS_END = 416 * MiB;
-constexpr int CW_TMO = 0, CW_BAR = 4096;
+constexpr int CW_TMO = 0, CW_BAR = 4096, CW_Q = 16384;
 constexpr int SPART_F = 16 + 16 + 16 * 128;
 
 constexpr int RING_BYTES = 131072;
@@ -96,7 +96,7 @@
             }
     }
 };
-struct EpiResid {
+template <int MODE> struct EpiResid {
     static constexpr bool PERM = true, AFTER_DRAIN = false;
     const float* xold; float* xnew; bf16_t* xb; float* ssq; float alpha;
     __device__ __forceinline__ void operator()(const f32x4 (&acc)[2][2][4][2], const Unit& u, int wr, int wc, int fr, int fq) const {
@@ -108,12 +108,16 @@
                 const int row = u.pm * BM + ai * HALF + wr * 64 + m * 16 + fr; const size_t off = (size_t)row * DM + col0; float ss = 0.f;
 #pragma unroll
                 for (int bj = 0; bj < 2; ++bj) {
-                    const f32x4 o0 = *(const f32x4*)(xold + off + bj * HALF), o1 = *(const f32x4*)(xold + off + bj * HALF + 4);
+                    f32x4 o0, o1;
+                    if (MODE == 0) { o0 = *(const f32x4*)(xold + off + bj * HALF); o1 = *(const f32x4*)(xold + off + bj * HALF + 4); }
+                    else { const u32x4 w = *(const u32x4*)(xb + off + bj * HALF);
+                        o0 = (f32x4){__uint_as_float(w.x << 16), __uint_as_float(w.x & 0xffff0000u), __uint_as_float(w.y << 16), __uint_as_float(w.y & 0xffff0000u)};
+                        o1 = (f32x4){__uint_as_float(w.z << 16), __uint_as_float(w.z & 0xffff0000u), __uint_as_float(w.w << 16), __uint_as_float(w.w & 0xffff0000u)}; }
                     const f32x4 n0 = o0 + acc[ai][bj][m][0] * alpha, n1 = o1 + acc[ai][bj][m][1] * alpha;
-                    *(f32x4*)(xnew + off + bj * HALF) = n0; *(f32x4*)(xnew + off + bj * HALF + 4) = n1;
                     ss += (n0[0] * n0[0] + n0[1] * n0[1]) + (n0[2] * n0[2] + n0[3] * n0[3]) + (n1[0] * n1[0] + n1[1] * n1[1]) + (n1[2] * n1[2] + n1[3] * n1[3]);
-                    u32x4 w; w.x = cvt_pk_bf16(n0[0], n0[1]); w.y = cvt_pk_bf16(n0[2], n0[3]); w.z = cvt_pk_bf16(n1[0], n1[1]); w.w = cvt_pk_bf16(n1[2], n1[3]);
-                    *(u32x4*)(xb + off + bj * HALF) = w;
+                    if (MODE == 2) { *(f32x4*)(xnew + off + bj * HALF) = n0; *(f32x4*)(xnew + off + bj * HALF + 4) = n1; }
+                    else { u32x4 w; w.x = cvt_pk_bf16(n0[0], n0[1]); w.y = cvt_pk_bf16(n0[2], n0[3]); w.z = cvt_pk_bf16(n1[0], n1[1]); w.w = cvt_pk_bf16(n1[2], n1[3]);
+                        *(u32x4*)(xb + off + bj * HALF) = w; }
                 }
                 ss += __shfl_xor(ss, 16); ss += __shfl_xor(ss, 32);
                 if (fq == 0) ssq[(size_t)row * 16 + u.pn * 4 + wc] = ss;
@@ -345,8 +349,14 @@
 };
 
 __device__ __forceinline__ void p0_transpose_item(const float* W, int K, int N, bf16_t* WT, int drow0, int k0, int n0, const float* gain, LAS float* scr, int lane) {
-#pragma unroll 8
-    for (int i = 0; i < 32; ++i) { const int kk = 2 * i + (lane >> 5); float v = W[(size_t)(k0 + kk) * N + n0 + (lane & 31)]; if (gain) v *= gain[k0 + kk]; scr[kk * 33 + (lane & 31)] = v; }
+    const int rr = lane >> 3, c4 = 4 * (lane & 7);
+    f32x4 v[8]; float g[8];
+#pragma unroll
+    for (int i = 0; i < 8; ++i) { const int kk = 8 * i + rr; v[i] = *(const f32x4*)(W + (size_t)(k0 + kk) * N + n0 + c4); g[i] = gain ? gain[k0 + kk] : 1.f; }
+#pragma unroll
+    for (int i = 0; i < 8; ++i) { const int kk = 8 * i + rr;
+#pragma unroll
+        for (int j = 0; j < 4; ++j) scr[kk * 33 + c4 + j] = v[i][j] * g[i]; }
     LDS_WAIT(); asm volatile("" ::: "memory");
     const int c = lane & 7;
 #pragma unroll
@@ -372,16 +382,22 @@
         { const int nb = DM / 32, k0 = 64 * (r / nb), n0 = 32 * (r % nb); p0_transpose_item(a.in[I_WOUT], DM, DM, (bf16_t*)(F.ws + WS_WOUT), n0, k0, n0, nullptr, scr, F.lane); }
     }
     bf16_t* XB = (bf16_t*)(F.ws + WS_XB); float* SSQ = (float*)(F.ws + WS_SSQ);
-    for (int m = gw; m < MT; m += NGW) {
-        const float* xrow = (m < MP) ? a.in[I_XP] + (size_t)m * DM : a.in[I_XS] + (size_t)(m - MP) * DM;
-        const f32x4* xr = (const f32x4*)xrow + F.lane; f32x4 v[4]; float s = 0.f;
-#pragma unroll
-        for (int j = 0; j < 4; ++j) { v[j] = xr[64 * j]; s += (v[j].x * v[j].x + v[j].y * v[j].y) + (v[j].z * v[j].z + v[j].w * v[j].w); }
-        s = wave_sum(s);
-        u32x2* o8 = (u32x2*)(XB + (size_t)m * DM) + F.lane;
-#pragma unroll
-        for (int j = 0; j < 4; ++j) { u32x2 w; w.x = cvt_pk_bf16(v[j].x, v[j].y); w.y = cvt_pk_bf16(v[j].z, v[j].w); o8[64 * j] = w; }
-        if (F.lane < 16) SSQ[(size_t)m * 16 + F.lane] = (F.lane == 0) ? s : 0.f;
+    for (int m0 = gw; m0 < MT; m0 += 2 * NGW) {
+        const int m1 = (m0 + NGW < MT) ? m0 + NGW : m0;
+        const float* xr0 = (m0 < MP) ? a.in[I_XP] + (size_t)m0 * DM : a.in[I_XS] + (size_t)(m0 - MP) * DM;
+        const float* xr1 = (m1 < MP) ? a.in[I_XP] + (size_t)m1 * DM : a.in[I_XS] + (size_t)(m1 - MP) * DM;
+        f32x4 v0[4], v1[4]; float s0 = 0.f, s1 = 0.f;
+#pragma unroll
+        for (int j = 0; j < 4; ++j) { v0[j] = ((const f32x4*)xr0)[F.lane + 64 * j]; v1[j] = ((const f32x4*)xr1)[F.lane + 64 * j]; }
+#pragma unroll
+        for (int j = 0; j < 4; ++j) { s0 += (v0[j].x * v0[j].x + v0[j].y * v0[j].y) + (v0[j].z * v0[j].z + v0[j].w * v0[j].w); s1 += (v1[j].x * v1[j].x + v1[j].y * v1[j].y) + (v1[j].z * v1[j].z + v1[j].w * v1[j].w); }
+#pragma unroll
+        for (int o = 1; o < 64; o <<= 1) { s0 += __shfl_xor(s0, o); s1 += __shfl_xor(s1, o); }
+        u32x2* o0 = (u32x2*)(XB + (size_t)m0 * DM) + F.lane; u32x2* o1 = (u32x2*)(XB + (size_t)m1 * DM) + F.lane;
+#pragma unroll
+        for (int j = 0; j < 4; ++j) { u32x2 w; w.x = cvt_pk_bf16(v0[j].x, v0[j].y); w.y = cvt_pk_bf16(v0[j].z, v0[j].w); o0[64 * j] = w;
+                                      u32x2 w1; w1.x = cvt_pk_bf16(v1[j].x, v1[j].y); w1.y = cvt_pk_bf16(v1[j].z, v1[j].w); o1[64 * j] = w1; }
+        if (F.lane < 16) { SSQ[(size_t)m0 * 16 + F.lane] = (F.lane == 0) ? s0 : 0.f; SSQ[(size_t)m1 * 16 + F.lane] = (F.lane == 0) ? s1 : 0.f; }
     }
     const int gt = F.vcu * 512 + F.tid, NGT = F.G * 512;
     bf16_t* WT = (bf16_t*)(F.ws + WS_WTRIL);
@@ -403,7 +419,7 @@
     __syncthreads();
 }
 
-__device__ __forceinline__ void mini_gemm_resid(Frame& F, const bf16_t* A, const bf16_t* Bt, int K, const float* xold, int xoff, float* xnew, bf16_t* xb, float alpha) {
+template <int MODE> __device__ __forceinline__ void mini_gemm_resid(Frame& F, const bf16_t* A, const bf16_t* Bt, int K, const float* xold, int xoff, float* xnew, bf16_t* xb, float alpha) {
     LAS float* red = (LAS float*)F.lds;
     LAS float* ssr = (LAS float*)(F.lds + 32768);
     float* SSQ = (float*)(F.ws + WS_SSQ);
@@ -429,8 +445,11 @@
         for (int w = 0; w < 8; ++w) { const f32x2 p = *(const LAS f32x2*)(red + (w * 64 + F.lane) * 16 + e); sum += p; }
         const int row = MP + 16 * rb + fr, col = 64 * cb + 16 * (e >> 2) + 4 * fq + (e & 3);
         const size_t off = (size_t)row * DM + col;
-        const f32x2 xo = *(const f32x2*)(xold + off - (size_t)xoff * DM); const f32x2 xn = xo + sum * alpha;
-        *(f32x2*)(xnew + off) = xn; *(unsigned*)(xb + off) = cvt_pk_bf16(xn[0], xn[1]);
+        f32x2 xo;
+        if (MODE == 0) xo = *(const f32x2*)(xold + off - (size_t)xoff * DM);
+        else { const unsigned w = *(const unsigned*)(xb + off); xo = (f32x2){__uint_as_float(w << 16), __uint_as_float(w & 0xffff0000u)}; }
+        const f32x2 xn = xo + sum * alpha;
+        if (MODE == 2) *(f32x2*)(xnew + off) = xn; else *(unsigned*)(xb + off) = cvt_pk_bf16(xn[0], xn[1]);
         float ss = xn[0] * xn[0] + xn[1] * xn[1]; ss += __shfl_xor(ss, 16); ss += __shfl_xor(ss, 32);
         if (fq == 0) ssr[F.wave * 16 + fr] = ss;
         __syncthreads();
@@ -475,7 +494,6 @@
 #define DMA_TILE(t, boff) do { const size_t go_ = (size_t)(t) * 64 * AW; const unsigned bo_ = lds0 + (boff) + wid * 1024; \
         glds16(ksrc0 + go_, (unsigned)__builtin_amdgcn_readfirstlane(bo_)); glds16(ksrc1 + go_, (unsigned)__builtin_amdgcn_readfirstlane(bo_ + 8192)); \
         glds16(vsrc0 + go_, (unsigned)__builtin_amdgcn_readfirstlane(bo_ + 16384)); glds16(vsrc1 + go_, (unsigned)__builtin_amdgcn_readfirstlane(bo_ + 16384 + 8192)); } while (0)
-    VM_WAIT();
     DMA_TILE(0, 0); DMA_TILE(1, BUFB);
     bf16x8 qr[4];
     { const bf16_t* Qw = Qb + (rowbase + qw + r32) * AW + (2 * h + mi) * 64 + hi * 8;
@@ -542,27 +560,29 @@
     }
     l_reg += __shfl_xor(l_reg, 32);
     WAIT_BAR(0);
+    int hiF = hi, r32F = r32; asm volatile("" : "+v"(hiF), "+v"(r32F));
     LAS float* linv = (LAS float*)(lds + L_LINV);
-    if (hi == 0) linv[(mi * 4 + sub) * 32 + r32] = l_reg;
-    LAS float* stg = (LAS float*)lds + sub * 4096;
+    if (hiF == 0) linv[(mi * 4 + sub) * 32 + r32F] = l_reg;
+    LAS float* stg = (LAS float*)lds + sub * 4096 + hiF * 512 + r32F;
     if (mi == 1) {
 #pragma unroll
         for (int r = 0; r < 16; ++r)
 #pragma unroll
-            for (int d = 0; d < 4; ++d) stg[crow(r, hi) * 128 + d * 32 + r32] = o[d][r];
+            for (int d = 0; d < 4; ++d) stg[crow(r, 0) * 128 + d * 32] = o[d][r];
     }
     WAIT_BAR(0);
     if (mi == 0) {
         float sg[4];
 #pragma unroll
-        for (int d = 0; d < 4; ++d) sg[d] = subln[d * 32 + r32] * (1.f - LAM_INIT);
-        bf16_t* dst = MIX + (rowbase + qw) * DM + h * 128 + r32;
-#pragma unroll
-        for (int r = 0; r < 16; ++r) { const int row = crow(r, hi);
-            const float a = __builtin_amdgcn_rcpf(linv[sub * 32 + row]), bq = lam * __builtin_amdgcn_rcpf(linv[(4 + sub) * 32 + row]);
+        for (int d = 0; d < 4; ++d) sg[d] = subln[d * 32 + r32F] * (1.f - LAM_INIT);
+        bf16_t* dst = MIX + (rowbase + qw + 4 * hiF) * DM + h * 128 + r32F;
+        const LAS float* lv = linv + sub * 32 + 4 * hiF;
+#pragma unroll
+        for (int r = 0; r < 16; ++r) { const int row = crow(r, 0);
+            const float a = __builtin_amdgcn_rcpf(lv[row]), bq = lam * __builtin_amdgcn_rcpf(lv[128 + row]);
             float v[4]; float ss = 0.f;
 #pragma unroll
-            for (int d = 0; d < 4; ++d) { v[d] = o[d][r] * a - bq * stg[row * 128 + d * 32 + r32]; ss += v[d] * v[d]; }
+            for (int d = 0; d < 4; ++d) { v[d] = o[d][r] * a - bq * stg[row * 128 + d * 32]; ss += v[d] * v[d]; }
             ss += __shfl_xor(ss, 1); ss += __shfl_xor(ss, 2); ss += __shfl_xor(ss, 4); ss += __shfl_xor(ss, 8); ss += __shfl_xor(ss, 16);
             const float sc = __builtin_amdgcn_rsqf(ss * (1.f / 128.f) + EPS);
 #pragma unroll
@@ -598,17 +618,21 @@
             const bf16x8 vf = (bf16x8){lo[0], lo[1], lo[2], lo[3], hh[0], hh[1], hh[2], hh[3]};
             o[d] = __builtin_amdgcn_mfma_f32_32x32x16_bf16(__builtin_bit_cast(bf16x8, aw), vf, o[d], 0, 0, 0); }
     }
-#pragma unroll
-    for (int r = 0; r < 16; ++r) { const int i = 32 * ib + crow(r, hi); const float bi = bs[g * 128 + i];
-#pragma unroll
-        for (int d = 0; d < 2; ++d) { const int ch = g * 128 + (2 * chh + d) * 32 + r32;
+    int hiF = hi, r32F = r32; asm volatile("" : "+v"(hiF), "+v"(r32F));
+#pragma unroll
+    for (int r = 0; r < 16; ++r) { const int i = 32 * ib + crow(r, 0) + 4 * hiF; const float bi = bs[g * 128 + i];
+#pragma unroll
+        for (int d = 0; d < 2; ++d) { const int ch = g * 128 + (2 * chh + d) * 32 + r32F;
             const float uu = bf2f(Ub[(row0 + i) * AW + ch]);
             MIX[(row0 + i) * DM + 512 + ch] = (bf16_t)(cvt_pk_bf16(uu * (o[d][r] + bi), 0.f) & 0xffffu); } }
     WAIT_BAR(0);
 }
 
-__device__ __forceinline__ void sample_stream_unit(int b, int h, int half, const float* ck, const float* cv, const int* pt, const bf16_t* Qb, float* spart, LAS unsigned char* lds) {
-    const int tid = threadIdx.x, lane = tid & 63, fr = lane & 15, fq = lane >> 4; const int wid = __builtin_amdgcn_readfirstlane(tid >> 6);
+__device__ __forceinline__ void sample_unit(int b, int h, const float* ck, const float* cv, const int* pt, const bf16_t* Qb, const bf16_t* Kb, const bf16_t* Vb, const bf16_t* Ub,
+                                            const float* gs, const float* wsp, const float* bsp, bf16_t* MIX, const float* subln, float lam, LAS unsigned char* lds) {
+    int tid = threadIdx.x; const int wid = __builtin_amdgcn_readfirstlane(tid >> 6);
+    asm volatile("" : "+v"(tid));
+    const int lane = tid & 63, fr = lane & 15, fq = lane >> 4;
     LAS float* P = (LAS float*)(lds + wid * 4096);
     LAS float* Fv = P + 512;
     const LAS float* btl = (const LAS float*)(lds + L_BTAB);
@@ -624,78 +648,82 @@
     f32x2 o[16];
 #pragma unroll
     for (int i = 0; i < 16; ++i) o[i] = (f32x2){0.f, 0.f};
+    LAS int* pids = (LAS int*)(P + 640);
+    if (lane < 8) pids[lane] = pt[b * NPAGES + wid * 8 + lane];
+    LDS_WAIT(); asm volatile("" ::: "memory");
+    f32x4 kr[2][2][2][2];
+    const __amdgpu_buffer_rsrc_t rk = __builtin_amdgcn_make_buffer_rsrc((void*)ck, 0, 0x7fffffff, 0x00020000), rv = __builtin_amdgcn_make_buffer_rsrc((void*)cv, 0, 0x7fffffff, 0x00020000);
+    const int kvoff = fr * (AW * 4) + fq * 32, vvoff = lane * 8;
+#define LOAD_K(nb_) do { const int pid_ = __builtin_amdgcn_readfirstlane(pids[(nb_) >> 2]); const int kro_ = (pid_ * PAGE + ((nb_) & 3) * 32) * (AW * 4) + (2 * h) * 256; \
+        _Pragma("unroll") for (int kb = 0; kb < 2; ++kb) _Pragma("unroll") for (int mi = 0; mi < 2; ++mi) _Pragma("unroll") for (int kk = 0; kk < 2; ++kk) { \
+            const int so_ = kro_ + kb * 16 * (AW * 4) + mi * 256 + kk * 128; \
+            kr[kb][mi][kk][0] = __builtin_bit_cast(f32x4, __builtin_amdgcn_raw_buffer_load_b128(rk, kvoff, so_, 2)); kr[kb][mi][kk][1] = __builtin_bit_cast(f32x4, __builtin_amdgcn_raw_buffer_load_b128(rk, kvoff + 16, so_, 2)); } } while (0)
+    LOAD_K(0);
+    f32x2 va[16], vb[16];
+#define LOAD_V(dst, nb_, half_) do { const int pid_ = __builtin_amdgcn_readfirstlane(pids[(nb_) >> 2]); const int vro_ = (pid_ * PAGE + ((nb_) & 3) * 32 + 16 * (half_)) * (AW * 4) + h * 512; \
+        _Pragma("unroll") for (int k = 0; k < 16; ++k) dst[k] = __builtin_bit_cast(f32x2, __builtin_amdgcn_raw_buffer_load_b64(rv, vvoff, vro_ + k * (AW * 4), 2)); } while (0)
+#define PV_HALF(src, half_) do { _Pragma("unroll") for (int k = 0; k < 16; ++k) { const LAS f32x4* pp = (const LAS f32x4*)(P + (16 * (half_) + k) * 16); const f32x4 p0 = pp[0], p1 = pp[1], p2 = pp[2], p3 = pp[3]; \
+        _Pragma("unroll") for (int j = 0; j < 4; ++j) { o[j] += src[k] * p0[j]; o[4 + j] += src[k] * p1[j]; o[8 + j] += src[k] * p2[j]; o[12 + j] += src[k] * p3[j]; } \
+        if (k & 1) __builtin_amdgcn_sched_barrier(0); } } while (0)
+    LOAD_V(va, 0, 0);
 #pragma unroll 1
-    for (int pg = 0; pg < 4; ++pg) {
-        const int pgi = half * 32 + wid * 4 + pg; const int pid = __builtin_amdgcn_readfirstlane(pt[b * NPAGES + pgi]);
-#pragma unroll 1
-        for (int bt_ = 0; bt_ < 4; ++bt_) {
-            const size_t krow0 = (size_t)pid * PAGE + bt_ * 32; const int kpos0 = pgi * PAGE + bt_ * 32;
-            f32x4 kr[2][2][2][2];
+    for (int nb = 0; nb < 32; ++nb) {
+        const int kpos0 = (wid * 8 + (nb >> 2)) * PAGE + (nb & 3) * 32;
+        f32x4 s[2][2];
+#pragma unroll
+        for (int kb = 0; kb < 2; ++kb)
+#pragma unroll
+            for (int mi = 0; mi < 2; ++mi) { f32x4 a = (f32x4){0.f, 0.f, 0.f, 0.f};
+#pragma unroll
+                for (int kk = 0; kk < 2; ++kk) { const f32x4 x = kr[kb][mi][kk][0], y = kr[kb][mi][kk][1];
+                    u32x4 w; w.x = cvt_pk_bf16(x[0], x[1]); w.y = cvt_pk_bf16(x[2], x[3]); w.z = cvt_pk_bf16(y[0], y[1]); w.w = cvt_pk_bf16(y[2], y[3]);
+                    a = __builtin_amdgcn_mfma_f32_16x16x32_bf16(__builtin_bit_cast(bf16x8, w), qf[mi][kk], a, 0, 0, 0); }
+                s[kb][mi] = a; }
+        const int nbn = (nb + 1 < 32) ? nb + 1 : 31;
+        LOAD_K(nbn);
+        LOAD_V(vb, nb, 1);
+#pragma unroll
+        for (int mi = 0; mi < 2; ++mi) { const LAS float* bt = btl + (2 * h + mi) * 128;
+            if (kpos0 > 8048) {
+#pragma unroll
+                for (int kb = 0; kb < 2; ++kb)
+#pragma unroll
+                    for (int j = 0; j < 4; ++j) { int d = SEQ + fr - (kpos0 + 16 * kb + 4 * fq + j); d = d > 127 ? 127 : d; s[kb][mi][j] += bt[d]; }
+            } else { const float b31 = bt[127]; s[0][mi] += b31; s[1][mi] += b31; }
+        }
+#pragma unroll
+        for (int mi = 0; mi < 2; ++mi) {
+            float bm = __builtin_fmaxf(MX3(s[0][mi][0], s[0][mi][1], s[0][mi][2]), MX3(s[0][mi][3], s[1][mi][0], s[1][mi][1])); bm = MX3(bm, s[1][mi][2], s[1][mi][3]);
+            bm = __builtin_fmaxf(bm, __shfl_xor(bm, 16)); bm = __builtin_fmaxf(bm, __shfl_xor(bm, 32));
+            const float mnew = __builtin_fmaxf(m[mi], bm); const float fsc = __builtin_amdgcn_exp2f(m[mi] - mnew); m[mi] = mnew; ls[mi] *= fsc;
 #pragma unroll
             for (int kb = 0; kb < 2; ++kb)
 #pragma unroll
-                for (int mi = 0; mi < 2; ++mi)
-#pragma unroll
-                    for (int kk = 0; kk < 2; ++kk) { const f32x4* p = (const f32x4*)(ck + (krow0 + 16 * kb + fr) * AW + (2 * h + mi) * 64 + 32 * kk + 8 * fq); kr[kb][mi][kk][0] = p[0]; kr[kb][mi][kk][1] = p[1]; }
-            f32x2 vv[16];
-#pragma unroll
-            for (int k = 0; k < 16; ++k) vv[k] = *(const f32x2*)(cv + (krow0 + k) * AW + h * 128 + 2 * lane);
-            f32x4 s[2][2];
-#pragma unroll
-            for (int kb = 0; kb < 2; ++kb)
-#pragma unroll
-                for (int mi = 0; mi < 2; ++mi) { f32x4 a = (f32x4){0.f, 0.f, 0.f, 0.f};
-#pragma unroll
-                    for (int kk = 0; kk < 2; ++kk) { const f32x4 x = kr[kb][mi][kk][0], y = kr[kb][mi][kk][1];
-                        u32x4 w; w.x = cvt_pk_bf16(x[0], x[1]); w.y = cvt_pk_bf16(x[2], x[3]); w.z = cvt_pk_bf16(y[0], y[1]); w.w = cvt_pk_bf16(y[2], y[3]);
-                        a = __builtin_amdgcn_mfma_f32_16x16x32_bf16(__builtin_bit_cast(bf16x8, w), qf[mi][kk], a, 0, 0, 0); }
-                    s[kb][mi] = a; }
-#pragma unroll
-            for (int mi = 0; mi < 2; ++mi) { const LAS float* bt = btl + (2 * h + mi) * 128;
-                if (kpos0 > 8048) {
-#pragma unroll
-                    for (int kb = 0; kb < 2; ++kb)
-#pragma unroll
-                        for (int j = 0; j < 4; ++j) { int d = SEQ + fr - (kpos0 + 16 * kb + 4 * fq + j); d = d > 127 ? 127 : d; s[kb][mi][j] += bt[d]; }
-                } else { const float b31 = bt[127]; s[0][mi] += b31; s[1][mi] += b31; }
-            }
-            float fsc[2];
-#pragma unroll
-            for (int mi = 0; mi < 2; ++mi) {
-                float bm = __builtin_fmaxf(MX3(s[0][mi][0], s[0][mi][1], s[0][mi][2]), MX3(s[0][mi][3], s[1][mi][0], s[1][mi][1])); bm = MX3(bm, s[1][mi][2], s[1][mi][3]);
-                bm = __builtin_fmaxf(bm, __shfl_xor(bm, 16)); bm = __builtin_fmaxf(bm, __shfl_xor(bm, 32));
-                const float mnew = __builtin_fmaxf(m[mi], bm); fsc[mi] = __builtin_amdgcn_exp2f(m[mi] - mnew); m[mi] = mnew; ls[mi] *= fsc[mi];
-#pragma unroll
-                for (int kb = 0; kb < 2; ++kb)
-#pragma unroll
-                    for (int j = 0; j < 4; ++j) { const float p = __builtin_amdgcn_exp2f(s[kb][mi][j] - mnew); ls[mi] += p; if (fr < 8) P[(16 * kb + 4 * fq + j) * 16 + mi * 8 + fr] = p; }
-                if (fr < 8 && fq == 0) Fv[mi * 8 + fr] = fsc[mi];
-            }
-            LDS_WAIT(); asm volatile("" ::: "memory");
-            { const LAS f32x4* fp = (const LAS f32x4*)Fv; const f32x4 f0 = fp[0], f1 = fp[1], f2 = fp[2], f3 = fp[3];
-#pragma unroll
-              for (int j = 0; j < 4; ++j) { o[j] *= f0[j]; o[4 + j] *= f1[j]; o[8 + j] *= f2[j]; o[12 + j] *= f3[j]; } }
-            f32x2 vw[16];
-#pragma unroll
-            for (int k = 0; k < 16; ++k) vw[k] = *(const f32x2*)(cv + (krow0 + 16 + k) * AW + h * 128 + 2 * lane);
-#pragma unroll
-            for (int k = 0; k < 16; ++k) { const LAS f32x4* pp = (const LAS f32x4*)(P + k * 16); const f32x4 p0 = pp[0], p1 = pp[1], p2 = pp[2], p3 = pp[3];
-#pragma unroll
-                for (int j = 0; j < 4; ++j) { o[j] += vv[k] * p0[j]; o[4 + j] += vv[k] * p1[j]; o[8 + j] += vv[k] * p2[j]; o[12 + j] += vv[k] * p3[j]; } }
-#pragma unroll
-            for (int k = 0; k < 16; ++k) { const LAS f32x4* pp = (const LAS f32x4*)(P + (16 + k) * 16); const f32x4 p0 = pp[0], p1 = pp[1], p2 = pp[2], p3 = pp[3];
-#pragma unroll
-                for (int j = 0; j < 4; ++j) { o[j] += vw[k] * p0[j]; o[4 + j] += vw[k] * p1[j]; o[8 + j] += vw[k] * p2[j]; o[12 + j] += vw[k] * p3[j]; } }
-            LDS_WAIT(); asm volatile("" ::: "memory");
+                for (int j = 0; j < 4; ++j) { const float p = __builtin_amdgcn_exp2f(s[kb][mi][j] - mnew); ls[mi] += p; if (fr < 8) P[(16 * kb + 4 * fq + j) * 16 + mi * 8 + fr] = p; }
+            if (fr < 8 && fq == 0) Fv[mi * 8 + fr] = fsc;
         }
-    }
+        LDS_WAIT(); asm volatile("" ::: "memory");
+        { const LAS f32x4* fp = (const LAS f32x4*)Fv; const f32x4 f0 = fp[0], f1 = fp[1], f2 = fp[2], f3 = fp[3];
+#pragma unroll
+          for (int j = 0; j < 4; ++j) { o[j] *= f0[j]; o[4 + j] *= f1[j]; o[8 + j] *= f2[j]; o[12 + j] *= f3[j]; } }
+        PV_HALF(va, 0);
+        asm volatile("" ::: "memory");
+        LOAD_V(va, nbn, 0);
+        PV_HALF(vb, 1);
+        LDS_WAIT(); asm volatile("" ::: "memory");
+    }
+#undef LOAD_V
+#undef PV_HALF
+#undef LOAD_K
 #pragma unroll
     for (int mi = 0; mi < 2; ++mi) { float l = ls[mi]; l += __shfl_xor(l, 16); l += __shfl_xor(l, 32);
         if (fr < 8 && fq == 0) { part[wid * SPART_F + mi * 8 + fr] = m[mi]; part[wid * SPART_F + 16 + mi * 8 + fr] = l; } }
 #pragma unroll
     for (int i = 0; i < 16; ++i) *(LAS f32x2*)(part + wid * SPART_F + 32 + i * 128 + 2 * lane) = o[i];
     __syncthreads();
-    { const int d = tid & 127, qg = tid >> 7; float* dst = spart + (size_t)((b * 4 + h) * 2 + half) * SPART_F;
+    int tidF = tid; asm volatile("" : "+v"(tidF));
+    LAS float* tot = (LAS float*)lds;
+    { const int d = tidF & 127, qg = tidF >> 7;
 #pragma unroll
       for (int e = 0; e < 4; ++e) { const int qm = qg * 4 + e; float mx = -INFINITY;
 #pragma unroll
@@ -703,38 +731,36 @@
           float a = 0.f, l = 0.f;
 #pragma unroll
           for (int w = 0; w < 8; ++w) { const float f = __builtin_amdgcn_exp2f(part[w * SPART_F + qm] - mx); a += f * part[w * SPART_F + 32 + qm * 128 + d]; l += f * part[w * SPART_F + 16 + qm]; }
-          dst[32 + qm * 128 + d] = a; if (d == 0) { dst[qm] = mx; dst[16 + qm] = l; } } }
-    __syncthreads();
-}
-
-__device__ __forceinline__ void sample_combine(int b, int h, const float* spart, const bf16_t* Qb, const bf16_t* Kb, const bf16_t* Vb, bf16_t* MIX, const float* subln, float lam, LAS unsigned char* lds) {
-    const int tid = threadIdx.x, lane = tid & 63;
-    LAS float* SN = (LAS float*)lds;
-    LAS float* W0 = SN + 128, *W1 = W0 + 16, *LI = W1 + 16, *PJ = LI + 16;
-    const LAS float* btl = (const LAS float*)(lds + L_BTAB);
-    const float* s0 = spart + (size_t)((b * 4 + h) * 2) * SPART_F; const float* s1 = s0 + SPART_F;
-    if (tid < 128) { const int mi = tid >> 6, q = (tid >> 3) & 7, j = tid & 7; float s = -INFINITY;
+          tot[32 + qm * 128 + d] = a; if (d == 0) { tot[qm] = mx; tot[16 + qm] = l; } } }
+    LAS float* SN = (LAS float*)(lds + 16384);
+    LAS float* W0 = SN + 128, *LI = W0 + 16, *PJ = LI + 16;
+    if (tidF < 128) { const int mi = tidF >> 6, q = (tidF >> 3) & 7, j = tidF & 7; float sv = -INFINITY;
         if (j <= q) { const bf16_t* qp = Qb + (size_t)(MP + b * 8 + q) * AW + (2 * h + mi) * 64; const bf16_t* kp = Kb + (size_t)(MP + b * 8 + j) * AW + (2 * h + mi) * 64; float a = 0.f;
             for (int d = 0; d < 64; ++d) a += bf2f(qp[d]) * bf2f(kp[d]);
-            s = a + btl[(2 * h + mi) * 128 + (q - j)]; }
-        SN[(mi * 8 + q) * 8 + j] = s; }
+            sv = a + btl[(2 * h + mi) * 128 + (q - j)]; }
+        SN[(mi * 8 + q) * 8 + j] = sv; }
     __syncthreads();
-    if (tid < 16) { const int qm = tid; float mx = __builtin_fmaxf(s0[qm], s1[qm]);
+    if (tidF < 16) { const int qm = tidF; float mx = tot[qm];
         for (int j = 0; j < 8; ++j) mx = __builtin_fmaxf(mx, SN[qm * 8 + j]);
-        const float w0 = __builtin_amdgcn_exp2f(s0[qm] - mx), w1 = __builtin_amdgcn_exp2f(s1[qm] - mx); float l = w0 * s0[16 + qm] + w1 * s1[16 + qm];
+        const float w0 = __builtin_amdgcn_exp2f(tot[qm] - mx); float l = w0 * tot[16 + qm];
         for (int j = 0; j < 8; ++j) { const float p = __builtin_amdgcn_exp2f(SN[qm * 8 + j] - mx); PJ[qm * 8 + j] = p; l += p; }
-        W0[qm] = w0; W1[qm] = w1; LI[qm] = 1.f / l; }
+        W0[qm] = w0; LI[qm] = 1.f / l; }
     __syncthreads();
-    { const int q = tid >> 6, d = 2 * lane; float v[2];
+    { const int q = tidF >> 6, d = 2 * (tidF & 63); float v[2];
 #pragma unroll
       for (int e = 0; e < 2; ++e) { float om[2];
 #pragma unroll
-          for (int mi = 0; mi < 2; ++mi) { const int qm = mi * 8 + q; float a = W0[qm] * s0[32 + qm * 128 + d + e] + W1[qm] * s1[32 + qm * 128 + d + e];
+          for (int mi = 0; mi < 2; ++mi) { const int qm = mi * 8 + q; float a = W0[qm] * tot[32 + qm * 128 + d + e];
               for (int j = 0; j <= q; ++j) a += PJ[qm * 8 + j] * bf2f(Vb[(size_t)(MP + b * 8 + j) * AW + h * 128 + d + e]);
               om[mi] = a * LI[qm]; }
           v[e] = om[0] - lam * om[1]; }
       const float ss = wave_sum(v[0] * v[0] + v[1] * v[1]); const float sc = __builtin_amdgcn_rsqf(ss * (1.f / 128.f) + EPS) * (1.f - LAM_INIT);
       *(unsigned*)(MIX + (size_t)(MP + b * 8 + q) * DM + h * 128 + d) = cvt_pk_bf16(v[0] * sc * subln[d], v[1] * sc * subln[d + 1]); }
+#pragma unroll
+    for (int e2 = 0; e2 < 2; ++e2) { const int e = tidF + 512 * e2, i = e >> 7, ch = h * 128 + (e & 127); float a = bsp[h * 128 + i];
+        for (int j = 0; j <= i; ++j) a += wsp[(h * 128 + i) * 128 + j] * gs[(size_t)(b * 8 + j) * AW + ch];
+        const float uu = bf2f(Ub[(size_t)(MP + b * 8 + i) * AW + ch]);
+        MIX[(size_t)(MP + b * 8 + i) * DM + 512 + ch] = (bf16_t)(cvt_pk_bf16(uu * a, 0.f) & 0xffffu); }
     __syncthreads();
 }
 #undef MX3
@@ -759,7 +785,7 @@
 #define BOTH(k) (IN(k) && IN((k) + 1))
     bf16_t* XB = (bf16_t*)(F.ws + WS_XB); bf16_t* Hb = (bf16_t*)(F.ws + WS_H); bf16_t* MIXb = (bf16_t*)(F.ws + WS_MIX);
     bf16_t *Qb = (bf16_t*)(F.ws + WS_Q), *Kb = (bf16_t*)(F.ws + WS_K), *Vb = (bf16_t*)(F.ws + WS_V), *Ub = (bf16_t*)(F.ws + WS_U), *GVb = (bf16_t*)(F.ws + WS_GV);
-    float* X1 = (float*)(F.ws + WS_X1); float* SSQ = (float*)(F.ws + WS_SSQ);
+    float* SSQ = (float*)(F.ws + WS_SSQ);
     const LAS float* rstab = (const LAS float*)(F.lds + RSTAB_OFF);
 
     if (IN(0)) { p0_prologue(F, args); if (BOTH(0)) GRID_BAR(); }
@@ -772,9 +798,9 @@
     }
     if (IN(2)) {
         pg8::Gemm g{Hb, (const bf16_t*)(F.ws + WS_WD1), MP, DM, DFF}; pg8::StaticOrder S; S.init(MP, DM, F.G, (int)blockIdx.x);
-        pg8::EpiResid E{args.in[I_XP], X1, XB, SSQ, 0.5f};
-        pg8::gemm_phase<pg8::EpiResid, pg8::StaticOrder, true, true>(F.lds, g, S, E);
-        mini_gemm_resid(F, Hb, (const bf16_t*)(F.ws + WS_WD1), DFF, args.in[I_XS], MP, X1, XB, 0.5f);
+        pg8::EpiResid<0> E{args.in[I_XP], nullptr, XB, SSQ, 0.5f};
+        pg8::gemm_phase<pg8::EpiResid<0>, pg8::StaticOrder, true, true>(F.lds, g, S, E);
+        mini_gemm_resid<0>(F, Hb, (const bf16_t*)(F.ws + WS_WD1), DFF, args.in[I_XS], MP, nullptr, XB, 0.5f);
         if (BOTH(2)) GRID_BAR();
     }
     if (IN(3)) {
@@ -785,49 +811,46 @@
         if (BOTH(3)) GRID_BAR();
     }
     if (IN(4)) {
-        { const float* BT = (const float*)(F.ws + WS_BTAB); LAS float* btl = (LAS float*)(F.lds + att::L_BTAB); for (int e = F.tid; e < 1024; e += 512) btl[e] = BT[e]; }
-        __syncthreads();
-        for (int u = F.vcu; u < 256; u += F.G) att::sample_stream_unit(u >> 3, (u >> 1) & 3, u & 1, args.in[I_CK], args.in[I_CV], args.page_table, Qb, (float*)(F.ws + WS_SPART), F.lds);
-        for (int u = F.vcu; u < 512; u += F.G) att::spatial_unit(u >> 2, u & 3, GVb, Ub, (const bf16_t*)(F.ws + WS_WTRIL), args.in[I_BS], MIXb, F.lds);
-        for (int e = F.vcu * 512 + F.tid; e < MS * AW; e += F.G * 512) { const int r = e >> 9, ch = e & 511, g = ch >> 7, i = r & 7, bb = r >> 3; float a = args.in[I_BS][g * 128 + i];
-            for (int j = 0; j <= i; ++j) a += args.in[I_WS][(g * 128 + i) * 128 + j] * F.out[O_GS + (size_t)(bb * 8 + j) * AW + ch];
-            const float uu = bf2f(Ub[(size_t)(MP + r) * AW + ch]);
-            MIXb[(size_t)(MP + r) * DM + 512 + ch] = (bf16_t)(cvt_pk_bf16(uu * a, 0.f) & 0xffffu); }
-        if (BOTH(4)) GRID_BAR();
-    }
-    if (IN(5)) {
         float lam;
         { const float a = wave_sum(args.in[I_LQ1][F.lane] * args.in[I_LK1][F.lane]), c = wave_sum(args.in[I_LQ2][F.lane] * args.in[I_LK2][F.lane]); lam = __expf(a) - __expf(c) + LAM_INIT; }
         { const float* BT = (const float*)(F.ws + WS_BTAB); LAS float* btl = (LAS float*)(F.lds + att::L_BTAB); for (int e = F.tid; e < 1024; e += 512) btl[e] = BT[e]; }
+        const int qid = (F.vcu * 8) / F.G;
+        unsigned* qh = F.ctl + CW_Q + 64 * qid;
+        volatile LAS unsigned* QW = F.MISC + 16;
+        if (F.tid == 0) QW[0] = __hip_atomic_fetch_add(qh, 1u, __ATOMIC_RELAXED, __HIP_MEMORY_SCOPE_AGENT);
         __syncthreads();
-        for (int u = F.vcu; u < 128; u += F.G) att::sample_combine(u >> 2, u & 3, (const float*)(F.ws + WS_SPART), Qb, Kb, Vb, MIXb, args.in[I_SUBLN], lam, F.lds);
-        for (int u = F.vcu; u < 256; u += F.G) { const int bh = u >> 5, s = u & 31;
-            att::attn_unit(bh >> 2, bh & 3, 63 - s, Qb, Kb, Vb, MIXb, args.in[I_SUBLN], lam, F.lds);
-            att::attn_unit(bh >> 2, bh & 3, s, Qb, Kb, Vb, MIXb, args.in[I_SUBLN], lam, F.lds); }
+#define NEXT_TICKET(body) do { unsigned tn_ = 0u; if (F.tid == 0) tn_ = __hip_atomic_fetch_add(qh, 1u, __ATOMIC_RELAXED, __HIP_MEMORY_SCOPE_AGENT); body; if (F.tid == 0) QW[0] = tn_; __syncthreads(); t = __builtin_amdgcn_readfirstlane((int)QW[0]); } while (0)
+        int t = __builtin_amdgcn_readfirstlane((int)QW[0]);
+        while (t < 16) { const int u = qid * 16 + t;
+            NEXT_TICKET(att::sample_unit(u >> 2, u & 3, args.in[I_CK], args.in[I_CV], args.page_table, Qb, Kb, Vb, Ub, F.out + O_GS, args.in[I_WS], args.in[I_BS], MIXb, args.in[I_SUBLN], lam, F.lds)); }
+        while (t < 80) { NEXT_TICKET(att::attn_unit(qid >> 2, qid & 3, 79 - t, Qb, Kb, Vb, MIXb, args.in[I_SUBLN], lam, F.lds)); }
+        while (t < 96) { const int c = qid * 16 + (t - 80);
+            NEXT_TICKET(for (int g = 0; g < 4; ++g) att::spatial_unit(c, g, GVb, Ub, (const bf16_t*)(F.ws + WS_WTRIL), args.in[I_BS], MIXb, F.lds)); }
+#undef NEXT_TICKET
+        if (BOTH(4)) GRID_BAR();
+    }
+    if (IN(5)) {
+        pg8::Gemm g{MIXb, (const bf16_t*)(F.ws + WS_WOUT), MP, DM, DM}; pg8::StaticOrder S; S.init(MP, DM, F.G, (int)blockIdx.x);
+        pg8::EpiResid<1> E{nullptr, nullptr, XB, SSQ, 1.0f};
+        pg8::gemm_phase<pg8::EpiResid<1>, pg8::StaticOrder, true, true>(F.lds, g, S, E);
+        mini_gemm_resid<1>(F, MIXb, (const bf16_t*)(F.ws + WS_WOUT), DM, nullptr, 0, nullptr, XB, 1.0f);
         if (BOTH(5)) GRID_BAR();
     }
     if (IN(6)) {
-        pg8::Gemm g{MIXb, (const bf16_t*)(F.ws + WS_WOUT), MP, DM, DM}; pg8::StaticOrder S; S.init(MP, DM, F.G, (int)blockIdx.x);
-        pg8::EpiResid E{X1, X1, XB, SSQ, 1.0f};
-        pg8::gemm_phase<pg8::EpiResid, pg8::StaticOrder, true, true>(F.lds, g, S, E);
-        mini_gemm_resid(F, MIXb, (const bf16_t*)(F.ws + WS_WOUT), DM, X1, 0, X1, XB, 1.0f);
-        if (BOTH(6)) GRID_BAR();
-    }
-    if (IN(7)) {
         pg8::Gemm g{XB, (const bf16_t*)(F.ws + WS_WGU2), MT, NGU, DM}; pg8::StaticOrder S; S.init(MT, NGU, F.G, (int)blockIdx.x);
         rstab_fill(F, S);
         pg8::EpiSwiGLU E{Hb, rstab};
         pg8::gemm_phase<pg8::EpiSwiGLU, pg8::StaticOrder, true, true>(F.lds, g, S, E);
+        if (BOTH(6)) GRID_BAR();
+    }
+    if (IN(7)) {
+        pg8::Gemm g{Hb, (const bf16_t*)(F.ws + WS_WD2), MP, DM, DFF}; pg8::StaticOrder S; S.init(MP, DM, F.G, (int)blockIdx.x);
+        pg8::EpiResid<2> E{nullptr, F.out, XB, SSQ, 0.5f};
+        pg8::gemm_phase<pg8::EpiResid<2>, pg8::StaticOrder, true, true>(F.lds, g, S, E);
+        mini_gemm_resid<2>(F, Hb, (const bf16_t*)(F.ws + WS_WD2), DFF, nullptr, 0, F.out, XB, 0.5f);
         if (BOTH(7)) GRID_BAR();
     }
     if (IN(8)) {
-        pg8::Gemm g{Hb, (const bf16_t*)(F.ws + WS_WD2), MP, DM, DFF}; pg8::StaticOrder S; S.init(MP, DM, F.G, (int)blockIdx.x);
-        pg8::EpiResid E{X1, F.out, XB, SSQ, 0.5f};
-        pg8::gemm_phase<pg8::EpiResid, pg8::StaticOrder, true, true>(F.lds, g, S, E);
-        mini_gemm_resid(F, Hb, (const bf16_t*)(F.ws + WS_WD2), DFF, X1, 0, F.out, XB, 0.5f);
-        if (BOTH(8)) GRID_BAR();
-    }
-    if (IN(9)) {
         const unsigned bad = (N_LAUNCHES != PER_PHASE) ? __hip_atomic_load(F.ctl + CW_BAR + XB_TMO, __ATOMIC_RELAXED, __HIP_MEMORY_SCOPE_AGENT) : 0u;
         const int gw = F.vcu * NWAVES + F.wave, NGW = F.G * NWAVES; const float* gf = args.in[I_NFIN];
         const int ln9 = (int)__builtin_amdgcn_mbcnt_hi(~0u, __builtin_amdgcn_mbcnt_lo(~0u, 0u));
```

Measured after the change: 1.320 ms. 12.0% less time.
